# Kernel tuning notes

Hardware: AMD Instinct MI355X
Metric: run time of the kernel (lower is better)

## Reference

```python
"""Hybrid parallel-head-group decoder (HGRN2 | gated DeltaNet | Mamba-2 SSD | retention), one inference step over DEPTH layers.

Each layer: h = h + W_out[l] @ concat_g( gate_g * mixer_g(RMSNorm(h)) ), where all four head groups read columns of ONE
combined input projection W_in[l]. A final RMSNorm follows the last layer. 16 learned meta tokens are prepended to every
prompt sequence (positions 0..15) and dropped from y_prompt; sample sequences already hold them in their recurrent state.

Inputs:
  x_prompt       (BATCH, SEQ, D_MODEL)
  x_sample       (DEC_BATCH, DEC_SEQ, D_MODEL)      tokens at positions PAST_LEN .. PAST_LEN+DEC_SEQ-1
  state_hgrn     (DEPTH, DEC_BATCH, HG_HEADS, HEAD_DIM, HEAD_DIM)   HGRN2 state S (forget/key dim, value dim)
  state_gdn      (DEPTH, DEC_BATCH, GDN_HEADS, HEAD_DIM, HEAD_DIM)  gated-delta state S (key dim, value dim)
  state_gdn_conv (DEPTH, DEC_BATCH, CONV_W-1, GDN_CONV_DIM)         last CONV_W-1 pre-conv q/k/v rows
  state_ssd      (DEPTH, DEC_BATCH, SSD_HEADS, SSD_STATE, HEAD_DIM) SSD state h (state dim, head dim)
  state_ssd_conv (DEPTH, DEC_BATCH, CONV_W-1, SSD_CONV_DIM)         last CONV_W-1 pre-conv x/B/C rows
  state_ret      (DEPTH, DEC_BATCH, RET_HEADS, HEAD_DIM, HEAD_DIM)  retention state (key dim, value dim)
  followed by the weights (per-layer arrays stacked on a leading DEPTH axis).
Returns the tuple
  (y_prompt (BATCH, SEQ, D_MODEL), y_sample (DEC_BATCH, DEC_SEQ, D_MODEL),
   new_hgrn_p, new_gdn_p, new_gdn_conv_p, new_ssd_p, new_ssd_conv_p, new_ret_p,   shapes as the state inputs with BATCH
   new_hgrn_s, new_gdn_s, new_gdn_conv_s, new_ssd_s, new_ssd_conv_s, new_ret_s)   shapes as the state inputs (DEC_BATCH)
"""
import math
import jax, jax.numpy as jnp
from jax import lax
import numpy as np

D_MODEL = 1024
BATCH = 8
SEQ = 2048
DEPTH = 4
DEC_BATCH = 128
DEC_SEQ = 1
PAST_LEN = 16384

N_MIXERS = 4
MIX_W = D_MODEL
GROUP_W = MIX_W // N_MIXERS
HEAD_DIM = 64
HG_HEADS = GROUP_W // HEAD_DIM
GDN_HEADS = GROUP_W // HEAD_DIM
SSD_HEADS = GROUP_W // HEAD_DIM
RET_HEADS = GROUP_W // HEAD_DIM
SSD_GROUPS = 2
SSD_STATE = 128
CONV_W = 4
GDN_CONV_DIM = 3 * GROUP_W
SSD_CONV_DIM = GROUP_W + 2 * SSD_GROUPS * SSD_STATE
N_META = 16
CHUNK = 64
ROPE_BASE = 10000.0
EPS = 1e-6
TINY = 1e-30
DT_MIN = 1e-3
DT_MAX = 1e-1
QK_SCALE = HEAD_DIM ** -0.5
IN_SIZES = (GROUP_W, GROUP_W, GROUP_W, GROUP_W,
            GDN_CONV_DIM, GROUP_W, GDN_HEADS, GDN_HEADS,
            SSD_CONV_DIM, GROUP_W, SSD_HEADS,
            GROUP_W, GROUP_W, GROUP_W, GROUP_W)
IN_DIM = sum(IN_SIZES)
F32 = jnp.float32


def group_rms_norm(x, w, groups):
    b, t, width = x.shape
    xg = x.astype(F32).reshape(b, t, groups, width // groups)
    xg = xg * lax.rsqrt(jnp.mean(xg * xg, axis=-1, keepdims=True) + EPS)
    return xg.reshape(b, t, width) * w


def rms_norm(x, w):
    return group_rms_norm(x, w, 1)


def group_norm(x, w, bias, groups):
    b, t, width = x.shape
    xg = x.astype(F32).reshape(b, t, groups, width // groups)
    mu = jnp.mean(xg, axis=-1, keepdims=True)
    xc = xg - mu
    xg = xc * lax.rsqrt(jnp.mean(xc * xc, axis=-1, keepdims=True) + EPS)
    return xg.reshape(b, t, width) * w + bias


def l2_normalize(x):
    return x * lax.rsqrt(jnp.sum(x * x, axis=-1, keepdims=True) + EPS)


def to_heads(x, n):
    b, t, w = x.shape
    return x.reshape(b, t, n, w // n).transpose(0, 2, 1, 3)


def from_heads(o):
    b, h, t, d = o.shape
    return o.transpose(0, 2, 1, 3).reshape(b, t, h * d)


def to_chunks(a):
    b, h, t = a.shape[:3]
    return jnp.moveaxis(a.reshape(b, h, t // CHUNK, CHUNK, *a.shape[3:]), 2, 0)


def from_chunks(o):
    o = jnp.moveaxis(o, 0, 2)
    return o.reshape(o.shape[0], o.shape[1], -1, o.shape[-1])


def masked_exp(diff, mask):
    return jnp.where(mask, jnp.exp(jnp.where(mask, diff, 0.0)), 0.0)


def causal_conv(u, ctx, w, b=None):
    full = jnp.concatenate([ctx.astype(u.dtype), u], axis=1)
    y = lax.conv_general_dilated(full, w[:, None, :].astype(u.dtype), window_strides=(1,), padding='VALID',
                                 dimension_numbers=('NWC', 'WIO', 'NWC'), feature_group_count=u.shape[-1])
    if b is not None:
        y = y + b
    return y, full[:, full.shape[1] - (CONV_W - 1):]


def rotary(x, pos):
    half = x.shape[-1] // 2
    inv_freq = 1.0 / (ROPE_BASE ** jnp.linspace(0.0, 1.0, half, dtype=F32))
    ang = pos[:, None] * inv_freq[None, :]
    cos, sin = jnp.cos(ang), jnp.sin(ang)
    x1, x2 = x[..., :half], x[..., half:]
    return jnp.concatenate([x1 * cos - x2 * sin, x2 * cos + x1 * sin], axis=-1)


def chunk_scalar_decay(S, xs):
    q, k, v, g = xs
    c = g.shape[-1]
    G = jnp.cumsum(g, axis=-1)
    causal = jnp.tril(jnp.ones((c, c), bool))
    decay = masked_exp(G[..., :, None] - G[..., None, :], causal)
    scores = jnp.einsum('bhik,bhjk->bhij', q, k) * decay
    o = (jnp.einsum('bhij,bhjv->bhiv', scores, v)
         + jnp.einsum('bhik,bhkv->bhiv', q * jnp.exp(G)[..., None], S))
    g_last = G[..., -1:]
    S_new = (jnp.exp(g_last)[..., None] * S
             + jnp.einsum('bhjk,bhjv->bhkv', k * jnp.exp(g_last - G)[..., None], v))
    return S_new, o


def step_scalar_decay(S, xs):
    q, k, v, g = xs
    S = jnp.exp(g)[..., None, None] * S + k[..., :, None] * v[..., None, :]
    return S, jnp.einsum('bhk,bhkv->bhv', q, S)


def chunk_vector_decay(S, xs):
    q, k, v, g = xs
    c = g.shape[2]
    G = jnp.cumsum(g, axis=2)
    causal = jnp.tril(jnp.ones((c, c), bool))
    diff = G[:, :, :, None, :] - G[:, :, None, :, :]
    decay = masked_exp(diff, causal[:, :, None])
    scores = jnp.einsum('bhik,bhjk,bhijk->bhij', q, k, decay)
    o = (jnp.einsum('bhij,bhjv->bhiv', scores, v)
         + jnp.einsum('bhik,bhkv->bhiv', q * jnp.exp(G), S))
    g_last = G[:, :, -1]
    S_new = (jnp.exp(g_last)[..., None] * S
             + jnp.einsum('bhjk,bhjv->bhkv', k * jnp.exp(g_last[:, :, None] - G), v))
    return S_new, o


def step_vector_decay(S, xs):
    q, k, v, g = xs
    S = jnp.exp(g)[..., None] * S + k[..., :, None] * v[..., None, :]
    return S, jnp.einsum('bhk,bhkv->bhv', q, S)


def chunk_gated_delta(S, xs):
    q, k, v, g, beta = xs
    c = g.shape[-1]
    G = jnp.cumsum(g, axis=-1)
    causal = jnp.tril(jnp.ones((c, c), bool))
    strict = jnp.tril(jnp.ones((c, c), bool), -1)
    decay = masked_exp(G[..., :, None] - G[..., None, :], causal)
    m = jnp.where(strict, jnp.einsum('bhik,bhjk->bhij', k, k) * decay * beta[..., :, None], 0.0)
    lhs = jnp.eye(c, dtype=m.dtype) + m
    rhs = jnp.concatenate([v * beta[..., None], k * (beta * jnp.exp(G))[..., None]], axis=-1)
    sol = lax.linalg.triangular_solve(lhs, rhs, left_side=True, lower=True, unit_diagonal=True)
    dv = v.shape[-1]
    u = sol[..., :dv] - jnp.einsum('bhik,bhkv->bhiv', sol[..., dv:], S)
    qk = jnp.einsum('bhik,bhjk->bhij', q, k) * decay
    o = (jnp.einsum('bhik,bhkv->bhiv', q * jnp.exp(G)[..., None], S)
         + jnp.einsum('bhij,bhjv->bhiv', qk, u))
    g_last = G[..., -1:]
    S_new = (jnp.exp(g_last)[..., None] * S
             + jnp.einsum('bhjk,bhjv->bhkv', k * jnp.exp(g_last - G)[..., None], u))
    return S_new, o


def step_gated_delta(S, xs):
    q, k, v, g, beta = xs
    S = jnp.exp(g)[..., None, None] * S
    u = beta[..., None] * (v - jnp.einsum('bhk,bhkv->bhv', k, S))
    S = S + k[..., :, None] * u[..., None, :]
    return S, jnp.einsum('bhk,bhkv->bhv', q, S)


def run_mixer(chunk_fn, step_fn, args, S0, prompt):
    if prompt:
        S, o_meta = chunk_fn(S0, tuple(a[:, :, :N_META] for a in args))
        S, o = lax.scan(chunk_fn, S, tuple(to_chunks(a[:, :, N_META:]) for a in args))
        return S, jnp.concatenate([o_meta, from_chunks(o)], axis=2)
    S, o = lax.scan(step_fn, S0, tuple(jnp.moveaxis(a, 2, 0) for a in args))
    return S, jnp.moveaxis(o, 0, 2)


def mixer(hn, pos, w_in_l, lb, hgrn_norm_w_l, gdn_conv_w_l, gdn_a_log_l, gdn_dt_bias_l, gdn_norm_w_l,
          ssd_conv_w_l, ssd_conv_b_l, ssd_a_log_l, ssd_dt_bias_l, ssd_d_l, ssd_norm_w_l,
          ret_norm_w_l, ret_norm_b_l, w_out_l,
          s_hgrn, s_gdn, gdn_ctx, s_ssd, ssd_ctx, s_ret, prompt):
    bsz, t, _ = hn.shape
    proj = jnp.einsum('btd,de->bte', hn, w_in_l)
    offsets = [int(o) for o in np.cumsum(IN_SIZES)[:-1]]
    (a_q, a_f, a_i, a_z, b_qkv, b_z, b_a, b_b, c_xbc, c_z, c_dt,
     d_q, d_k, d_v, d_z) = jnp.split(proj, offsets, axis=-1)

    a_k = (1.0 - lb) * jax.nn.sigmoid(-a_f)
    log_f = jnp.log(jnp.maximum(lb + (1.0 - lb) * jax.nn.sigmoid(a_f), TINY))
    s_hgrn, o_a = run_mixer(chunk_vector_decay, step_vector_decay,
                            (to_heads(jax.nn.silu(a_q), HG_HEADS) * QK_SCALE, to_heads(a_k, HG_HEADS),
                             to_heads(a_i, HG_HEADS), to_heads(log_f, HG_HEADS)), s_hgrn, prompt)
    y_a = group_rms_norm(from_heads(o_a), hgrn_norm_w_l, HG_HEADS) * jax.nn.silu(a_z)

    b_conv, gdn_ctx = causal_conv(b_qkv, gdn_ctx, gdn_conv_w_l)
    b_q, b_k, b_v = jnp.split(jax.nn.silu(b_conv), 3, axis=-1)
    b_g = jnp.swapaxes(-jnp.exp(gdn_a_log_l) * jax.nn.softplus(b_a + gdn_dt_bias_l), 1, 2)
    b_beta = jnp.swapaxes(jax.nn.sigmoid(b_b), 1, 2)
    s_gdn, o_b = run_mixer(chunk_gated_delta, step_gated_delta,
                           (l2_normalize(to_heads(b_q, GDN_HEADS)) * QK_SCALE, l2_normalize(to_heads(b_k, GDN_HEADS)),
                            to_heads(b_v, GDN_HEADS), b_g, b_beta), s_gdn, prompt)
    y_b = group_rms_norm(from_heads(o_b), gdn_norm_w_l, GDN_HEADS) * jax.nn.silu(b_z)

    c_conv, ssd_ctx = causal_conv(c_xbc, ssd_ctx, ssd_conv_w_l, ssd_conv_b_l)
    c_x, c_b, c_c = jnp.split(jax.nn.silu(c_conv), [GROUP_W, GROUP_W + SSD_GROUPS * SSD_STATE], axis=-1)
    dt_h = jnp.swapaxes(jax.nn.softplus(c_dt + ssd_dt_bias_l), 1, 2)
    x_h = to_heads(c_x, SSD_HEADS)
    b_h = jnp.repeat(to_heads(c_b, SSD_GROUPS), SSD_HEADS // SSD_GROUPS, axis=1)
    c_h = jnp.repeat(to_heads(c_c, SSD_GROUPS), SSD_HEADS // SSD_GROUPS, axis=1)
    s_ssd, o_c = run_mixer(chunk_scalar_decay, step_scalar_decay,
                           (c_h, b_h, x_h * dt_h[..., None], dt_h * (-jnp.exp(ssd_a_log_l))[:, None]),
                           s_ssd, prompt)
    o_c = o_c + ssd_d_l[:, None, None] * x_h
    y_c = group_rms_norm(from_heads(o_c) * jax.nn.silu(c_z), ssd_norm_w_l, SSD_GROUPS)

    ret_log_decay = jnp.log1p(-jnp.exp2(-5.0 - jnp.arange(RET_HEADS, dtype=F32)))
    ret_g = jnp.broadcast_to(ret_log_decay[None, :, None], (bsz, RET_HEADS, t))
    s_ret, o_d = run_mixer(chunk_scalar_decay, step_scalar_decay,
                           (rotary(to_heads(d_q, RET_HEADS), pos), rotary(to_heads(d_k, RET_HEADS), pos) * QK_SCALE,
                            to_heads(d_v, RET_HEADS), ret_g), s_ret, prompt)
    y_d = group_norm(from_heads(o_d), ret_norm_w_l, ret_norm_b_l, RET_HEADS) * jax.nn.silu(d_z)

    y = jnp.concatenate([y_a, y_b, y_c, y_d], axis=-1)
    out = jnp.einsum('bte,ed->btd', y, w_out_l)
    return out, (s_hgrn, s_gdn, gdn_ctx, s_ssd, ssd_ctx, s_ret)


def zero_states(bsz):
    return (jnp.zeros((bsz, HG_HEADS, HEAD_DIM, HEAD_DIM), F32),
            jnp.zeros((bsz, GDN_HEADS, HEAD_DIM, HEAD_DIM), F32),
            jnp.zeros((bsz, CONV_W - 1, GDN_CONV_DIM), F32),
            jnp.zeros((bsz, SSD_HEADS, SSD_STATE, HEAD_DIM), F32),
            jnp.zeros((bsz, CONV_W - 1, SSD_CONV_DIM), F32),
            jnp.zeros((bsz, RET_HEADS, HEAD_DIM, HEAD_DIM), F32))


def stack_states(states, i, like):
    return jnp.stack([s[i] for s in states]).astype(like.dtype)


def setup_inputs(seed: int = 0) -> dict:
    key = jax.random.key(seed)
    ks = jax.random.split(key, 28)

    def nrm(k, shape, scale):
        return scale * jax.random.normal(k, shape, F32)

    def gain(k, shape):
        return 1.0 + 0.05 * jax.random.normal(k, shape, F32)

    def a_log(k, n):
        return jnp.log(jax.random.uniform(k, (DEPTH, n), F32, 1.0, 16.0))

    def dt_bias(k, n):
        dt = jnp.exp(jax.random.uniform(k, (DEPTH, n), F32, math.log(DT_MIN), math.log(DT_MAX)))
        return dt + jnp.log(-jnp.expm1(-dt))

    return {
        'x_prompt': nrm(ks[0], (BATCH, SEQ, D_MODEL), 1.0),
        'x_sample': nrm(ks[1], (DEC_BATCH, DEC_SEQ, D_MODEL), 1.0),
        'state_hgrn': nrm(ks[2], (DEPTH, DEC_BATCH, HG_HEADS, HEAD_DIM, HEAD_DIM), 0.5),
        'state_gdn': nrm(ks[3], (DEPTH, DEC_BATCH, GDN_HEADS, HEAD_DIM, HEAD_DIM), 0.5),
        'state_gdn_conv': nrm(ks[4], (DEPTH, DEC_BATCH, CONV_W - 1, GDN_CONV_DIM), 1.0),
        'state_ssd': nrm(ks[5], (DEPTH, DEC_BATCH, SSD_HEADS, SSD_STATE, HEAD_DIM), 0.5),
        'state_ssd_conv': nrm(ks[6], (DEPTH, DEC_BATCH, CONV_W - 1, SSD_CONV_DIM), 1.0),
        'state_ret': nrm(ks[7], (DEPTH, DEC_BATCH, RET_HEADS, HEAD_DIM, HEAD_DIM), 2.0),
        'meta_tokens': nrm(ks[8], (N_META, D_MODEL), 1.0),
        'norm_w': gain(ks[9], (DEPTH, D_MODEL)),
        'w_in': nrm(ks[10], (DEPTH, D_MODEL, IN_DIM), D_MODEL ** -0.5),
        'hgrn_lb_logits': nrm(ks[11], (DEPTH, GROUP_W), 0.5),
        'hgrn_norm_w': gain(ks[12], (DEPTH, GROUP_W)),
        'gdn_conv_w': nrm(ks[13], (DEPTH, CONV_W, GDN_CONV_DIM), CONV_W ** -0.5),
        'gdn_a_log': a_log(ks[14], GDN_HEADS),
        'gdn_dt_bias': dt_bias(ks[15], GDN_HEADS),
        'gdn_norm_w': gain(ks[16], (DEPTH, GROUP_W)),
        'ssd_conv_w': nrm(ks[17], (DEPTH, CONV_W, SSD_CONV_DIM), CONV_W ** -0.5),
        'ssd_conv_b': nrm(ks[18], (DEPTH, SSD_CONV_DIM), 0.02),
        'ssd_a_log': a_log(ks[19], SSD_HEADS),
        'ssd_dt_bias': dt_bias(ks[20], SSD_HEADS),
        'ssd_d': gain(ks[21], (DEPTH, SSD_HEADS)),
        'ssd_norm_w': gain(ks[22], (DEPTH, GROUP_W)),
        'ret_norm_w': gain(ks[23], (DEPTH, GROUP_W)),
        'ret_norm_b': nrm(ks[24], (DEPTH, GROUP_W), 0.02),
        'w_out': nrm(ks[25], (DEPTH, MIX_W, D_MODEL), MIX_W ** -0.5),
        'final_norm_w': gain(ks[26], (D_MODEL,)),
    }


def reference(x_prompt, x_sample, state_hgrn, state_gdn, state_gdn_conv, state_ssd, state_ssd_conv, state_ret,
              meta_tokens, norm_w, w_in, hgrn_lb_logits, hgrn_norm_w, gdn_conv_w, gdn_a_log, gdn_dt_bias, gdn_norm_w,
              ssd_conv_w, ssd_conv_b, ssd_a_log, ssd_dt_bias, ssd_d, ssd_norm_w, ret_norm_w, ret_norm_b,
              w_out, final_norm_w):
    bsz = x_prompt.shape[0]
    lb_w = jax.nn.softmax(hgrn_lb_logits.astype(F32), axis=0)
    lb_all = jnp.maximum(jnp.cumsum(lb_w, axis=0) - lb_w[0], 0.0)

    meta = jnp.broadcast_to(meta_tokens.astype(F32)[None], (bsz, N_META, D_MODEL))
    hp = jnp.concatenate([meta, x_prompt.astype(F32)], axis=1)
    hs = x_sample.astype(F32)
    pos_p = jnp.arange(hp.shape[1], dtype=F32)
    pos_s = PAST_LEN + jnp.arange(hs.shape[1], dtype=F32)

    st_p, st_s = [], []
    for l in range(DEPTH):
        lw = (w_in[l], lb_all[l], hgrn_norm_w[l], gdn_conv_w[l], gdn_a_log[l], gdn_dt_bias[l], gdn_norm_w[l],
              ssd_conv_w[l], ssd_conv_b[l], ssd_a_log[l], ssd_dt_bias[l], ssd_d[l], ssd_norm_w[l],
              ret_norm_w[l], ret_norm_b[l], w_out[l])
        dp, sp = mixer(rms_norm(hp, norm_w[l]), pos_p, *lw, *zero_states(bsz), True)
        hp = hp + dp
        past = tuple(a[l].astype(F32) for a in (state_hgrn, state_gdn, state_gdn_conv,
                                                 state_ssd, state_ssd_conv, state_ret))
        ds, ss = mixer(rms_norm(hs, norm_w[l]), pos_s, *lw, *past, False)
        hs = hs + ds
        st_p.append(sp)
        st_s.append(ss)

    y_prompt = rms_norm(hp[:, N_META:], final_norm_w).astype(x_prompt.dtype)
    y_sample = rms_norm(hs, final_norm_w).astype(x_sample.dtype)
    return (y_prompt, y_sample,
            stack_states(st_p, 0, state_hgrn), stack_states(st_p, 1, state_gdn),
            stack_states(st_p, 2, state_gdn_conv), stack_states(st_p, 3, state_ssd),
            stack_states(st_p, 4, state_ssd_conv), stack_states(st_p, 5, state_ret),
            stack_states(st_s, 0, state_hgrn), stack_states(st_s, 1, state_gdn),
            stack_states(st_s, 2, state_gdn_conv), stack_states(st_s, 3, state_ssd),
            stack_states(st_s, 4, state_ssd_conv), stack_states(st_s, 5, state_ret))
```

## Files before the change

kernel.hip:

```cpp
#include <hip/hip_runtime.h>
#include <hip/hip_cooperative_groups.h>
#include <cstdio>
#include <cstdint>

#define LAS __attribute__((address_space(3)))
typedef unsigned short bf16_t;
typedef short bf16x8 __attribute__((ext_vector_type(8)));
typedef float f32x4 __attribute__((ext_vector_type(4)));
typedef unsigned u32x4 __attribute__((ext_vector_type(4)));
typedef unsigned u32x2 __attribute__((ext_vector_type(2)));

constexpr int DM = 1024, NB = 8, SEQ = 2048, DEPTH = 4, DECB = 128, NMETA = 16, TP = SEQ + NMETA;
constexpr int MP = NB * TP;
constexpr int MROWS = MP + DECB;
constexpr int IN_DIM = 4108, NBIG = 4096, NSM = 12;
constexpr int PASTLEN = 16384;
constexpr float EPSF = 1e-6f;
constexpr int PC_AQ = 0, PC_AF = 256, PC_AI = 512, PC_AZ = 768, PC_BQKV = 1024, PC_BZ = 1792, PC_CXBC = 2048, PC_CZ = 2816, PC_DQ = 3072, PC_DK = 3328, PC_DV = 3584, PC_DZ = 3840;

constexpr size_t WS_BAR = 0;
constexpr size_t WS_WINT = 16384;
constexpr size_t WS_WOUTT = WS_WINT + (size_t)NBIG * DM * 2;
constexpr size_t WS_WSM = WS_WOUTT + (size_t)DM * DM * 2;
constexpr size_t WS_LB = WS_WSM + (size_t)DEPTH * NSM * DM * 4;
constexpr size_t WS_ROT = WS_LB + (size_t)DEPTH * 256 * 4;
constexpr size_t ROT_BYTES = ((size_t)(TP + 1) * 64 * 4 + 255) / 256 * 256;
constexpr size_t WS_H = WS_ROT + ROT_BYTES;
constexpr size_t WS_HB = WS_H + (size_t)MROWS * DM * 4;
constexpr size_t WS_RS = WS_HB + (size_t)MROWS * DM * 2;
constexpr size_t WS_PSM = WS_RS + (size_t)MROWS * 4;
constexpr size_t WS_PROJ = WS_PSM + (size_t)MROWS * NSM * 4;
constexpr size_t WS_Y = WS_PROJ + (size_t)MROWS * NBIG * 2;
constexpr size_t WS_E = WS_Y + (size_t)MROWS * DM * 2;
constexpr size_t WS_END = WS_E + (size_t)NB * 33 * 4 * 41728;

constexpr size_t O_YP = 0;
constexpr size_t O_YS = O_YP + (size_t)NB * SEQ * DM;
constexpr size_t O_HGRN_P = O_YS + (size_t)DECB * DM;
constexpr size_t O_GDN_P = O_HGRN_P + (size_t)DEPTH * NB * 4 * 64 * 64;
constexpr size_t O_GCONV_P = O_GDN_P + (size_t)DEPTH * NB * 4 * 64 * 64;
constexpr size_t O_SSD_P = O_GCONV_P + (size_t)DEPTH * NB * 3 * 768;
constexpr size_t O_SCONV_P = O_SSD_P + (size_t)DEPTH * NB * 4 * 128 * 64;
constexpr size_t O_RET_P = O_SCONV_P + (size_t)DEPTH * NB * 3 * 768;
constexpr size_t O_HGRN_S = O_RET_P + (size_t)DEPTH * NB * 4 * 64 * 64;
constexpr size_t O_GDN_S = O_HGRN_S + (size_t)DEPTH * DECB * 4 * 64 * 64;
constexpr size_t O_GCONV_S = O_GDN_S + (size_t)DEPTH * DECB * 4 * 64 * 64;
constexpr size_t O_SSD_S = O_GCONV_S + (size_t)DEPTH * DECB * 3 * 768;
constexpr size_t O_SCONV_S = O_SSD_S + (size_t)DEPTH * DECB * 4 * 128 * 64;
constexpr size_t O_RET_S = O_SCONV_S + (size_t)DEPTH * DECB * 3 * 768;
constexpr size_t O_END = O_RET_S + (size_t)DEPTH * DECB * 4 * 64 * 64;

struct Params {
    const float* x_prompt; const float* x_sample;
    const float* st_hgrn; const float* st_gdn; const float* st_gconv; const float* st_ssd; const float* st_sconv; const float* st_ret;
    const float* meta; const float* norm_w; const float* w_in; const float* lb_logits; const float* hgrn_norm_w;
    const float* gdn_conv_w; const float* gdn_a_log; const float* gdn_dt_bias; const float* gdn_norm_w;
    const float* ssd_conv_w; const float* ssd_conv_b; const float* ssd_a_log; const float* ssd_dt_bias; const float* ssd_d; const float* ssd_norm_w;
    const float* ret_norm_w; const float* ret_norm_b; const float* w_out; const float* final_norm_w;
    float* out; unsigned char* ws;
};

__device__ __forceinline__ float bf2f(bf16_t b) { return __uint_as_float(((unsigned)b) << 16); }
__device__ __forceinline__ bf16_t f2bf(float f) { unsigned u = __float_as_uint(f); u += 0x7FFFu + ((u >> 16) & 1u); return (bf16_t)(u >> 16); }
__device__ __forceinline__ unsigned pack_bf2(float lo, float hi) { return (unsigned)f2bf(lo) | ((unsigned)f2bf(hi) << 16); }
__device__ __forceinline__ float sigmoid_f(float x) { return __builtin_amdgcn_rcpf(1.0f + __expf(-x)); }
__device__ __forceinline__ float silu_f(float x) { return x * __builtin_amdgcn_rcpf(1.0f + __expf(-x)); }
__device__ __forceinline__ float softplus_f(float x) { return x > 20.0f ? x : log1pf(__expf(x)); }
__device__ __forceinline__ void lds_barrier() { asm volatile("s_waitcnt lgkmcnt(0)" ::: "memory"); __builtin_amdgcn_s_barrier(); asm volatile("" ::: "memory"); }
__device__ __forceinline__ int opaque_tid() { int t = threadIdx.x; asm volatile("" : "+v"(t)); return t; }
__device__ __forceinline__ float lane_xor(float v, int k, int lane) { return __int_as_float(__builtin_amdgcn_ds_bpermute((lane ^ k) << 2, __float_as_int(v))); }
__device__ __forceinline__ float lane_up(float v, int k, int lane) { return __int_as_float(__builtin_amdgcn_ds_bpermute(((lane - k) & 63) << 2, __float_as_int(v))); }
template <int CTRL> __device__ __forceinline__ float dpp_mov(float v) { return __int_as_float(__builtin_amdgcn_update_dpp(0, __float_as_int(v), CTRL, 0xf, 0xf, true)); }
__device__ __forceinline__ float sum4(float v) { v += dpp_mov<0xB1>(v); v += dpp_mov<0x4E>(v); return v; }
__device__ __forceinline__ float sum8(float v) { v = sum4(v); v += dpp_mov<0x141>(v); return v; }
__device__ __forceinline__ float sum16(float v) { v = sum8(v); v += dpp_mov<0x140>(v); return v; }
__device__ __forceinline__ float wave_sum(float v, int lane) { v = sum16(v); v += lane_xor(v, 16, lane); v += lane_xor(v, 32, lane); return v; }


#define XB_TMO      128
#define XB_XCNT(j)  (256  + 64 * (j))
#define XB_XSUB(j)  (1280 + 64 * (j))
#define XB_XGEN(j)  (2304 + 64 * (j))
#define XB_TOP      3328
#define XB_TOPGEN   3392
#define XCD_BAR_WORDS 3456
#define XB_SPIN_CAP (1u << 22)
__device__ __forceinline__ unsigned xb_ld(unsigned* p)              { return __hip_atomic_load(p, __ATOMIC_RELAXED, __HIP_MEMORY_SCOPE_AGENT); }
__device__ __forceinline__ unsigned xb_add(unsigned* p, unsigned v) { return __hip_atomic_fetch_add(p, v, __ATOMIC_RELAXED, __HIP_MEMORY_SCOPE_AGENT); }
__device__ __forceinline__ unsigned xb_xcc_id() { return (unsigned)__builtin_amdgcn_s_getreg((3 << 11) | 20) & 0xFu; }
#define XB_SPIN(cond, bar) do { unsigned _sp = 0; while (cond) { __builtin_amdgcn_s_sleep(1); \
    if ((++_sp & 255u) == 0u) { if (xb_ld(&(bar)[XB_TMO])) break; if (_sp > XB_SPIN_CAP) { atomicAdd(&(bar)[XB_TMO], 1u); break; } } } } while (0)
struct XcdBarrier { unsigned* bar; unsigned x; volatile LAS unsigned* st; };
__device__ __forceinline__ XcdBarrier xcd_barrier_post(unsigned* bar, volatile LAS unsigned* st) {
    XcdBarrier b; b.bar = bar; b.x = xb_xcc_id(); b.st = st;
    if (threadIdx.x == 0) (void)xb_add(&bar[XB_XCNT(b.x)], 1u);
    return b;
}
__device__ __forceinline__ void xcd_barrier_complete(unsigned* bar, unsigned x, unsigned& nloc, unsigned& nx) {
    const unsigned G = gridDim.x * gridDim.y * gridDim.z;
    unsigned sum, cnt, mine, sp = 0u;
    for (;;) {
        sum = 0u; cnt = 0u; mine = 0u;
#pragma unroll
        for (unsigned j = 0; j < 16; ++j) { const unsigned c = xb_ld(&bar[XB_XCNT(j)]); sum += c; cnt += (c > 0u) ? 1u : 0u; mine = (j == x) ? c : mine; }
        if (sum == G) break;
        __builtin_amdgcn_s_sleep(1);
        if ((++sp & 255u) == 0u) { if (xb_ld(&bar[XB_TMO])) break; if (sp > XB_SPIN_CAP) { atomicAdd(&bar[XB_TMO], 1u); break; } }
    }
    nloc = mine > 0u ? mine : 1u; nx = cnt > 0u ? cnt : 1u;
}
__device__ __forceinline__ void xcd_barrier(const XcdBarrier& b0) {
    asm volatile("s_waitcnt vmcnt(0)" ::: "memory");
    __syncthreads();
    if (threadIdx.x == 0) {
        XcdBarrier b = b0; { unsigned x = xb_xcc_id(); asm volatile("" : "+s"(x)); b.x = x; }
        unsigned* bar = b.bar;
        __builtin_amdgcn_s_waitcnt(0);
        unsigned nloc = b.st[0], nx = b.st[1];
        if (nloc == 0u) { xcd_barrier_complete(bar, b.x, nloc, nx); b.st[0] = nloc; b.st[1] = nx; }
        const unsigned old = xb_add(&bar[XB_XSUB(b.x)], 1u);
        const unsigned gen = old / nloc;
        if (old + 1u == (gen + 1u) * nloc) {
            __builtin_amdgcn_fence(__ATOMIC_RELEASE, "agent");
            asm volatile("s_waitcnt vmcnt(0)" ::: "memory");
            const unsigned og = xb_add(&bar[XB_TOP], 1u);
            const unsigned tg = og / nx;
            if (og + 1u == (tg + 1u) * nx) xb_add(&bar[XB_TOPGEN], 1u);
            else XB_SPIN(xb_ld(&bar[XB_TOPGEN]) == tg, bar);
            __builtin_amdgcn_fence(__ATOMIC_ACQUIRE, "agent");
            xb_add(&bar[XB_XGEN(b.x)], 1u);
            asm volatile("s_waitcnt vmcnt(0)" ::: "memory");
        } else {
            XB_SPIN(xb_ld(&bar[XB_XGEN(b.x)]) == gen, bar);
            __builtin_amdgcn_fence(__ATOMIC_ACQUIRE, "agent");
            asm volatile("s_waitcnt vmcnt(0)" ::: "memory");
        }
    }
    __syncthreads();
}

constexpr int FLAG_WORD0 = 3600;
__device__ __forceinline__ void flag_publish(unsigned* flag) {
    asm volatile("s_waitcnt vmcnt(0)" ::: "memory"); __syncthreads();
    if (threadIdx.x == 0) { __builtin_amdgcn_fence(__ATOMIC_RELEASE, "agent"); asm volatile("s_waitcnt vmcnt(0)" ::: "memory"); (void)xb_add(flag, 1u); }
}
__device__ __forceinline__ void flag_wait(unsigned* flag, unsigned target, unsigned* bar) {
    if (threadIdx.x == 0) { XB_SPIN(xb_ld(flag) < target, bar); __builtin_amdgcn_fence(__ATOMIC_ACQUIRE, "agent"); asm volatile("s_waitcnt vmcnt(0)" ::: "memory"); }
    __syncthreads();
}

namespace pg8 {
constexpr int BM = 256, BK = 64, HALF = 128, HTB = HALF * BK * 2, STAGE_BYTES = 8 * HTB, NXCD = 8, WGM = 8;
__host__ __device__ __forceinline__ int lds_byte(int r, int c) { const int st = (r >> 4) * 2 + (c >> 5), rr = r & 15, cc = c & 31, ob = rr * 64 + cc * 2; return st * 1024 + (ob ^ (((ob >> 9) & 1) << 5)); }
__host__ __device__ __forceinline__ void stage_rc(int b, int& R, int& C) { const int st = b / 1024, sb = b % 1024, swz = sb ^ (((sb >> 9) & 1) << 5); R = (st >> 1) * 16 + swz / 64; C = (st & 1) * 32 + (swz % 64) / 2; }
__host__ __device__ __forceinline__ int perm32(int rho) { const int n = rho >> 4, i = rho & 15; return 8 * (i >> 2) + 4 * n + (i & 3); }
struct Unit { int pm, pn; };
struct Gemm { const bf16_t* A; const bf16_t* Bt; int M, N, K; };
struct StaticOrder {
    int nM, nN, nwg, G, c;
    __host__ __device__ void init(int M, int N, int G_, int c_) { nM = M / BM; nN = N / BM; nwg = nM * nN; G = G_; c = c_; }
    __host__ __device__ bool next(int i, Unit& u) const {
        const long L = (long)i * G + c; if (L >= nwg) return false;
        int wgid = (int)L; { const int q = nwg / NXCD, r = nwg % NXCD, xcd = wgid % NXCD, off = wgid / NXCD; wgid = (xcd < r ? xcd * (q + 1) : r * (q + 1) + (xcd - r) * q) + off; }
        const int nig = WGM * nN, gid = wgid / nig, fm = gid * WGM, gsz = (nM - fm) < WGM ? (nM - fm) : WGM;
        u.pm = fm + ((wgid % nig) % gsz); u.pn = (wgid % nig) / gsz; return true;
    }
    __device__ __forceinline__ void a_ready(const Unit&) const {}
    __device__ __forceinline__ void done(const Unit&) const {}
};
typedef float f32x2_t __attribute__((ext_vector_type(2)));
typedef __bf16 bf16x2n_t __attribute__((ext_vector_type(2)));
struct OneUnit { int pm, pn;
    __device__ __forceinline__ bool next(int i, Unit& u) const { if (i) return false; u.pm = pm; u.pn = pn; return true; }
    __device__ __forceinline__ void a_ready(const Unit&) const {}
    __device__ __forceinline__ void done(const Unit&) const {}
};
__device__ __forceinline__ unsigned cvt_pk_bf16(float lo, float hi) { const f32x2_t f = {lo, hi}; return __builtin_bit_cast(unsigned, __builtin_convertvector(f, bf16x2n_t)); }

struct EpiProj {
    static constexpr bool PERM = true, AFTER_DRAIN = false;
    bf16_t* O; int ldc; const float* rs;
    __device__ __forceinline__ void operator()(const f32x4 (&acc)[2][2][4][2], const Unit& u, int wr, int wc, int fr, int fq) const {
        const int row0 = u.pm * BM + wr * 64 + fr; const int col0 = u.pn * BM + wc * 32 + 8 * fq;
#pragma unroll
        for (int ai = 0; ai < 2; ++ai)
#pragma unroll
            for (int m = 0; m < 4; ++m) { const int row = row0 + ai * HALF + m * 16; const float s = rs[row]; bf16_t* rowp = O + (size_t)row * ldc + col0;
#pragma unroll
                for (int bj = 0; bj < 2; ++bj) { const f32x4 v0 = acc[ai][bj][m][0] * s, v1 = acc[ai][bj][m][1] * s;
                    u32x4 w; w.x = cvt_pk_bf16(v0[0], v0[1]); w.y = cvt_pk_bf16(v0[2], v0[3]); w.z = cvt_pk_bf16(v1[0], v1[1]); w.w = cvt_pk_bf16(v1[2], v1[3]);
                    *(u32x4*)(rowp + bj * HALF) = w; } }
    }
};
struct EpiResid {
    static constexpr bool PERM = false, AFTER_DRAIN = false;
    float* C; int ldc;
    __device__ __forceinline__ void operator()(const f32x4 (&acc)[2][2][4][2], const Unit& u, int wr, int wc, int fr, int fq) const {
        const int row0 = u.pm * BM + wr * 64 + fr, col0 = u.pn * BM + wc * 32 + 4 * fq;
#pragma unroll
        for (int ai = 0; ai < 2; ++ai)
#pragma unroll
            for (int m = 0; m < 4; ++m) { float* rowp = C + (size_t)(row0 + ai * HALF + m * 16) * ldc + col0;
#pragma unroll
                for (int bj = 0; bj < 2; ++bj)
#pragma unroll
                    for (int n = 0; n < 2; ++n) { f32x4* p = (f32x4*)(rowp + bj * HALF + n * 16); *p = *p + acc[ai][bj][m][n]; } }
    }
};

template <class Epi, class Sched>
__device__ __forceinline__ void gemm_phase(LAS unsigned char* lds, const Gemm g, const Sched& S, const Epi& E) {
    const int tid = opaque_tid(), wid = __builtin_amdgcn_readfirstlane(tid >> 6), lane = tid & 63, wr = wid >> 2, wc = wid & 3, fr = lane & 15, fq = lane >> 4;
    const int K = g.K, nt = K / BK;
    unsigned voffA[2], voffB[2];
#pragma unroll
    for (int i = 0; i < 2; ++i) { int R, C; stage_rc(tid * 16 + i * 8192, R, C); const int Rb = Epi::PERM ? ((R & ~31) + perm32(R & 31)) : R;
        voffA[i] = (unsigned)(R * K + C) * 2u; voffB[i] = (unsigned)(Rb * K + C) * 2u; }
    const size_t kstep = (size_t)(BK * 2);
    const size_t hstep = (size_t)HALF * K * 2;
    const size_t tstep = 2 * hstep;
    const unsigned ldsw = (unsigned)wid * 1024u;
    const int aoff = lds_byte(wr * 64 + fr, fq * 8), boff = lds_byte(wc * 32 + fr, fq * 8);
#define PG8_SA(b, h) (((b) * 2 + (h)) * HTB)
#define PG8_SB(b, h) ((4 + (b) * 2 + (h)) * HTB)
#define PG8_STAGE(bufoff, gbase, voff) do { _Pragma("unroll") for (int _i = 0; _i < 2; ++_i) \
        __builtin_amdgcn_global_load_lds((const unsigned*)((const char*)(gbase) + (voff)[_i]), (LAS unsigned*)(lds + (bufoff) + ldsw + _i * 8192), 16, 0, 0); } while (0)
#define PG8_LDA(dst, b, h) do { _Pragma("unroll") for (int m = 0; m < 4; ++m) _Pragma("unroll") for (int k = 0; k < 2; ++k) dst[m][k] = *(const LAS bf16x8*)(lds + PG8_SA(b, h) + aoff + m * 2048 + k * 1024); } while (0)
#define PG8_LDB(dst, b, h) do { _Pragma("unroll") for (int n = 0; n < 2; ++n) _Pragma("unroll") for (int k = 0; k < 2; ++k) dst[n][k] = *(const LAS bf16x8*)(lds + PG8_SB(b, h) + boff + n * 2048 + k * 1024); } while (0)
#define PG8_MMA(ai, bj, At, Bt) do { __builtin_amdgcn_s_setprio(1); _Pragma("unroll") for (int m = 0; m < 4; ++m) _Pragma("unroll") for (int n = 0; n < 2; ++n) _Pragma("unroll") for (int k = 0; k < 2; ++k) \
        acc[ai][bj][m][n] = __builtin_amdgcn_mfma_f32_16x16x32_bf16(Bt[n][k], At[m][k], acc[ai][bj][m][n], 0, 0, 0); __builtin_amdgcn_s_setprio(0); } while (0)
#define PG8_WAIT_V(n) asm volatile("s_waitcnt vmcnt(" #n ")" ::: "memory")
#define PG8_WAIT_L(n) asm volatile("s_waitcnt lgkmcnt(" #n ")" ::: "memory")
#define PG8_BAR __builtin_amdgcn_s_barrier()
#define PG8_SCHED __builtin_amdgcn_sched_barrier(0)
    Unit cur, nxt; int ui = 0;
    if (!S.next(0, cur)) return;
    f32x4 acc[2][2][4][2];
#pragma unroll
    for (int a = 0; a < 2; ++a)
#pragma unroll
        for (int b = 0; b < 2; ++b)
#pragma unroll
            for (int m = 0; m < 4; ++m)
#pragma unroll
                for (int n = 0; n < 2; ++n) acc[a][b][m][n] = (f32x4){0.f, 0.f, 0.f, 0.f};
    bf16x8 At[4][2], B0[2][2], B1[2][2];
    const char* cA = (const char*)g.A + (size_t)cur.pm * tstep; const char* cB = (const char*)g.Bt + (size_t)cur.pn * tstep;
    S.a_ready(cur);
    PG8_STAGE(PG8_SB(0, 0), cB, voffB); PG8_STAGE(PG8_SA(0, 0), cA, voffA); PG8_STAGE(PG8_SB(0, 1), cB + hstep, voffB); PG8_STAGE(PG8_SA(0, 1), cA + hstep, voffA);
    if (wr == 1) PG8_BAR;
    PG8_WAIT_V(4); PG8_BAR;
    PG8_STAGE(PG8_SB(1, 0), cB + kstep, voffB); PG8_STAGE(PG8_SA(1, 0), cA + kstep, voffA); PG8_STAGE(PG8_SB(1, 1), cB + hstep + kstep, voffB);
    PG8_WAIT_V(6); PG8_BAR;
    for (;;) {
        const bool has_next = S.next(ui + 1, nxt);
        const char* nA = has_next ? (const char*)g.A + (size_t)nxt.pm * tstep : cA; const char* nB = has_next ? (const char*)g.Bt + (size_t)nxt.pn * tstep : cB;
        for (int t = 0; t < nt; t += 2) {
            const bool last = (t == nt - 2);
            const char* a1 = cA + (size_t)(t + 1) * kstep;
            const char* a2 = last ? nA : cA + (size_t)(t + 2) * kstep; const char* b2 = last ? nB : cB + (size_t)(t + 2) * kstep;
            const char* a3 = a2 + kstep; const char* b3 = b2 + kstep;
            if (last && has_next) S.a_ready(nxt);
            PG8_LDB(B0, 0, 0); PG8_SCHED; PG8_LDA(At, 0, 0); PG8_STAGE(PG8_SA(1, 1), a1 + hstep, voffA);
            PG8_WAIT_L(8); PG8_BAR; PG8_WAIT_L(0); PG8_MMA(0, 0, At, B0); PG8_BAR; PG8_SCHED;
            PG8_LDB(B1, 0, 1); PG8_STAGE(PG8_SB(0, 0), b2, voffB);
            PG8_BAR; PG8_WAIT_L(0); PG8_MMA(0, 1, At, B1); PG8_BAR;
            PG8_LDA(At, 0, 1); PG8_STAGE(PG8_SA(0, 0), a2, voffA);
            PG8_BAR; PG8_WAIT_L(0); PG8_MMA(1, 0, At, B0); PG8_BAR; PG8_SCHED;
            PG8_STAGE(PG8_SB(0, 1), b2 + hstep, voffB);
            PG8_WAIT_V(6); PG8_BAR; PG8_MMA(1, 1, At, B1); PG8_BAR;
            PG8_LDB(B0, 1, 0); PG8_SCHED; PG8_LDA(At, 1, 0); PG8_STAGE(PG8_SA(0, 1), a2 + hstep, voffA);
            PG8_WAIT_L(8); PG8_BAR; PG8_WAIT_L(0); PG8_MMA(0, 0, At, B0); PG8_BAR; PG8_SCHED;
            PG8_LDB(B1, 1, 1); PG8_STAGE(PG8_SB(1, 0), b3, voffB);
            PG8_BAR; PG8_WAIT_L(0); PG8_MMA(0, 1, At, B1); PG8_BAR;
            PG8_LDA(At, 1, 1); PG8_STAGE(PG8_SA(1, 0), a3, voffA);
            PG8_BAR; PG8_WAIT_L(0); PG8_MMA(1, 0, At, B0); PG8_BAR; PG8_SCHED;
            PG8_STAGE(PG8_SB(1, 1), b3 + hstep, voffB);
            PG8_WAIT_V(6); PG8_BAR; PG8_MMA(1, 1, At, B1); PG8_BAR;
        }
        if constexpr (!Epi::AFTER_DRAIN) { E(acc, cur, wr, wc, fr, fq); S.done(cur); }
        if (!has_next) break;
#pragma unroll
        for (int a = 0; a < 2; ++a)
#pragma unroll
            for (int b = 0; b < 2; ++b)
#pragma unroll
                for (int m = 0; m < 4; ++m)
#pragma unroll
                    for (int n = 0; n < 2; ++n) acc[a][b][m][n] = (f32x4){0.f, 0.f, 0.f, 0.f};
        cur = nxt; cA = nA; cB = nB; ++ui;
    }
    PG8_WAIT_V(0);
    if (wr == 0) PG8_BAR;
    PG8_BAR;
#undef PG8_SA
#undef PG8_SB
#undef PG8_STAGE
#undef PG8_LDA
#undef PG8_LDB
#undef PG8_MMA
#undef PG8_WAIT_V
#undef PG8_WAIT_L
#undef PG8_BAR
#undef PG8_SCHED
}
}

__device__ __forceinline__ int win_col(int n) { return n < 2048 ? n : (n < 3072 ? n + 8 : n + 12); }
__device__ __forceinline__ int win_smcol(int j) { return j < 8 ? 2048 + j : 3080 + (j - 8); }

__device__ __forceinline__ void convert_weights(const Params& p, int l_in, int l_out, LAS float* tile  , int tid, int blk, int nblk) {
    const int tiles_in = l_in >= 0 ? 64 * 16 : 0, tiles_out = l_out >= 0 ? 16 * 16 : 0;
    for (int t = blk; t < tiles_in + tiles_out; t += nblk) {
        const float* src; bf16_t* dst; int ld, n0, k0; const float* scale;
        if (t < tiles_in) { n0 = (t / 16) * 64; k0 = (t % 16) * 64; src = p.w_in + (size_t)l_in * DM * IN_DIM + win_col(n0); ld = IN_DIM; dst = (bf16_t*)(p.ws + WS_WINT); scale = p.norm_w + l_in * DM; }
        else { const int r = t - tiles_in; n0 = (r / 16) * 64; k0 = (r % 16) * 64; src = p.w_out + (size_t)l_out * DM * DM + n0; ld = DM; dst = (bf16_t*)(p.ws + WS_WOUTT); scale = nullptr; }
        __syncthreads();
#pragma unroll
        for (int n_ = 0; n_ < 8; ++n_) { const int e = tid + 512 * n_; const int kk = e >> 6, nn = e & 63; float v = src[(size_t)(k0 + kk) * ld + nn]; if (scale) v *= scale[k0 + kk]; tile[kk * 65 + nn] = v; }
        __syncthreads();
#pragma unroll
        for (int n_ = 0; n_ < 4; ++n_) { const int e = tid + 512 * n_; const int nn = e >> 5, kp = (e & 31) * 2; const unsigned w = pack_bf2(tile[kp * 65 + nn], tile[(kp + 1) * 65 + nn]);
            *(unsigned*)(dst + (size_t)(n0 + nn) * DM + k0 + kp) = w; }
    }
    __syncthreads();
}

__device__ void ph_prep(const Params& p_in, LAS unsigned char* lds_in, int blk, int nblk) {
    Params p = p_in; asm volatile("" : "+s"(p.ws), "+s"(p.out));
    LAS unsigned char* lds = lds_in; asm volatile("" : "+s"(lds));

    const int tid = opaque_tid();
    LAS float* tile = (LAS float*)lds;
    convert_weights(p, 0, 0, tile, tid, blk, nblk);
    for (int e = blk * 512 + tid; e < DEPTH * NSM * DM; e += nblk * 512) { const int l = e / (NSM * DM), r = e % (NSM * DM), j = r / DM, k = r % DM;
        ((float*)(p.ws + WS_WSM))[e] = p.w_in[(size_t)l * DM * IN_DIM + (size_t)k * IN_DIM + win_smcol(j)] * p.norm_w[l * DM + k]; }
    for (int c = blk * 512 + tid; c < 256; c += nblk * 512) { float lg[DEPTH], mx = -1e30f;
#pragma unroll
        for (int l = 0; l < DEPTH; ++l) { lg[l] = p.lb_logits[l * 256 + c]; mx = fmaxf(mx, lg[l]); }
        float s = 0.f;
#pragma unroll
        for (int l = 0; l < DEPTH; ++l) { lg[l] = expf(lg[l] - mx); s += lg[l]; }
        float cum = 0.f; const float w0 = lg[0] / s;
#pragma unroll
        for (int l = 0; l < DEPTH; ++l) { cum += lg[l] / s; ((float*)(p.ws + WS_LB))[l * 256 + c] = fmaxf(cum - w0, 0.f); } }
    for (int e = blk * 512 + tid; e < (TP + 1) * 32; e += nblk * 512) { const int pi = e >> 5, i = e & 31; const double pos = pi < TP ? (double)pi : (double)PASTLEN;
        const float invf = (float)(1.0 / pow(10000.0, (double)((float)i / 31.0f)));
        const double rev = pos * (double)invf * 0.15915494309189535; const float fr = (float)(rev - rint(rev));
        ((float*)(p.ws + WS_ROT))[e * 2 + 0] = __builtin_amdgcn_cosf(fr); ((float*)(p.ws + WS_ROT))[e * 2 + 1] = __builtin_amdgcn_sinf(fr); }
    float* h = (float*)(p.ws + WS_H);
    for (int e = blk * 512 + tid; e < MROWS * (DM / 4); e += nblk * 512) { const int row = e >> 8, c4 = (e & 255) * 4; const float* src;
        if (row < MP) { const int b = row / TP, t = row % TP; src = t < NMETA ? p.meta + t * DM : p.x_prompt + ((size_t)b * SEQ + (t - NMETA)) * DM; } else src = p.x_sample + (size_t)(row - MP) * DM;
        *(f32x4*)(h + (size_t)row * DM + c4) = *(const f32x4*)(src + c4); }
}

constexpr int MMAIN = 16384;
__device__ __forceinline__ void out_tail(const Params& p, int layer, LAS unsigned char* lds, int blk) {
    pg8::Gemm g{(const bf16_t*)(p.ws + WS_Y), (const bf16_t*)(p.ws + WS_WOUTT), MROWS, DM, DM};
    pg8::OneUnit S{MMAIN / 256, blk};
    pg8::EpiResid E{(float*)(p.ws + WS_H), DM};
    pg8::gemm_phase<pg8::EpiResid, pg8::OneUnit>(lds, g, S, E);
    flag_publish((unsigned*)(p.ws + WS_BAR) + FLAG_WORD0 + 2 * layer);
}
__device__ void ph_rownorm(const Params& p_in, int layer, LAS unsigned char* lds_in, int blk, int nblk) {
    Params p = p_in; asm volatile("" : "+s"(p.ws), "+s"(p.out));
    LAS unsigned char* lds = lds_in; asm volatile("" : "+s"(lds));
    const bool has_tail = layer > 0;
    if (has_tail && blk < 4) out_tail(p, layer - 1, lds, blk);

    const int tid = opaque_tid(), wid = tid >> 6, lane = tid & 63;
    const float* h = (const float*)(p.ws + WS_H); bf16_t* hb = (bf16_t*)(p.ws + WS_HB); float* rs = (float*)(p.ws + WS_RS); float* psm = (float*)(p.ws + WS_PSM);
    const float* wsm = (const float*)(p.ws + WS_WSM) + (size_t)layer * NSM * DM;
    for (int pass = 0; pass < 2; ++pass) {
    if (pass == 1 && has_tail) flag_wait((unsigned*)(p.ws + WS_BAR) + FLAG_WORD0 + 2 * (layer - 1), 4u, (unsigned*)(p.ws + WS_BAR));
    const int nb0 = has_tail ? nblk - 4 : nblk, b0 = has_tail ? blk - 4 : blk;
    const int r_lo = pass == 0 ? (b0 >= 0 ? b0 * 8 + wid : MMAIN) : MMAIN + blk * 8 + wid, r_hi = pass == 0 ? MMAIN : MROWS, r_st = (pass == 0 ? nb0 : nblk) * 8;
    for (int row = r_lo; row < r_hi; row += r_st) {
        f32x4 v[4]; float ss = 0.f;
#pragma unroll
        for (int j = 0; j < 4; ++j) { v[j] = *(const f32x4*)(h + (size_t)row * DM + j * 256 + lane * 4); ss += v[j][0] * v[j][0] + v[j][1] * v[j][1] + v[j][2] * v[j][2] + v[j][3] * v[j][3]; }
        ss = wave_sum(ss, lane); const float r = rsqrtf(ss * (1.0f / DM) + EPSF);
#pragma unroll
        for (int j = 0; j < 4; ++j) { u32x2 w; w.x = pack_bf2(v[j][0], v[j][1]); w.y = pack_bf2(v[j][2], v[j][3]); *(u32x2*)(hb + (size_t)row * DM + j * 256 + lane * 4) = w; }
        float mine = 0.f;
        for (int q = 0; q < NSM; ++q) { float d = 0.f;
#pragma unroll
            for (int j = 0; j < 4; ++j) { const f32x4 w = *(const f32x4*)(wsm + q * DM + j * 256 + lane * 4); d += v[j][0] * w[0] + v[j][1] * w[1] + v[j][2] * w[2] + v[j][3] * w[3]; }
            d = wave_sum(d, lane); if (lane == q) mine = d * r; }
        if (lane < NSM) psm[(size_t)row * NSM + lane] = mine;
        if (lane == 0) rs[row] = r;
    }
    }
}

__device__ void ph_gemm_in(const Params& p_in, int layer, LAS unsigned char* lds_in, int blk, int nblk) {
    Params p = p_in; asm volatile("" : "+s"(p.ws), "+s"(p.out));
    LAS unsigned char* lds = lds_in; asm volatile("" : "+s"(lds));

    pg8::Gemm g{(const bf16_t*)(p.ws + WS_HB), (const bf16_t*)(p.ws + WS_WINT), MROWS, NBIG, DM};
    pg8::StaticOrder S; S.init(MROWS, NBIG, nblk, blk);
    pg8::EpiProj E{(bf16_t*)(p.ws + WS_PROJ), NBIG, (const float*)(p.ws + WS_RS)};
    pg8::gemm_phase<pg8::EpiProj, pg8::StaticOrder>(lds, g, S, E);
}
__device__ void ph_gemm_out(const Params& p_in, int layer, LAS unsigned char* lds_in, int blk, int nblk) {
    Params p = p_in; asm volatile("" : "+s"(p.ws), "+s"(p.out));
    LAS unsigned char* lds = lds_in; asm volatile("" : "+s"(lds));

    pg8::Gemm g{(const bf16_t*)(p.ws + WS_Y), (const bf16_t*)(p.ws + WS_WOUTT), MMAIN, DM, DM};
    pg8::StaticOrder S; S.init(MMAIN, DM, nblk, blk);
    pg8::EpiResid E{(float*)(p.ws + WS_H), DM};
    pg8::gemm_phase<pg8::EpiResid, pg8::StaticOrder>(lds, g, S, E);
}

constexpr int TB = 16;
struct MixLds {
    static constexpr int QS = 0, KS = QS + TB * 128, VS = KS + TB * 128, DS = VS + TB * 128, ZS = DS + TB * 128, XS = ZS + TB * 128, OS = XS + TB * 128, BS = OS + TB * 128, SC = BS + TB * 2, END = SC + TB * 2;
};

struct SeqInfo { int row0, T, dec, b; };
__device__ __forceinline__ SeqInfo seq_info(int s) { SeqInfo q; if (s < NB) { q.row0 = s * TP; q.T = TP; q.dec = 0; q.b = s; } else { q.row0 = MP + (s - NB); q.T = 1; q.dec = 1; q.b = s - NB; } return q; }

__device__ __forceinline__ float preconv(const bf16_t* proj, const SeqInfo& q, int t, int col, const float* ctx  , int ch) {
    if (t >= 0) return bf2f(proj[(size_t)(q.row0 + t) * NBIG + col]);
    return ctx ? ctx[(3 + t) * 768 + ch] : 0.f;
}

template <int DK, int NV, bool DELTA, bool VECDEC>
__device__ __forceinline__ void recur_batch(float (&S)[DK / (64 / NV)], LAS float* L, int nb, int wid, int lane) {
    constexpr int KQ = 64 / NV, KR = DK / KQ, DVT = 8 * NV;
    const int kq = lane / NV, vv = lane % NV, vcol = wid * NV + vv, hh = vcol >> 6;
    for (int t = 0; t < nb; ++t) {
        float kk[KR], qq[KR];
#pragma unroll
        for (int i = 0; i < KR; ++i) { kk[i] = L[MixLds::KS + t * 128 + kq * KR + i]; qq[i] = L[MixLds::QS + t * 128 + kq * KR + i]; }
        const float v = L[MixLds::VS + t * 128 + vcol];
        if (DELTA) {
            const float dec = L[MixLds::DS + t * 128 + hh]; float pk = 0.f;
#pragma unroll
            for (int i = 0; i < KR; ++i) { S[i] *= dec; pk += kk[i] * S[i]; }
#pragma unroll
            for (int o = NV; o < 64; o <<= 1) pk += lane_xor(pk, o, lane);
            const float u = L[MixLds::BS + t] * (v - pk);
#pragma unroll
            for (int i = 0; i < KR; ++i) S[i] += kk[i] * u;
        } else if (VECDEC) {
#pragma unroll
            for (int i = 0; i < KR; ++i) S[i] = L[MixLds::DS + t * 128 + kq * KR + i] * S[i] + kk[i] * v;
        } else {
            const float dec = L[MixLds::DS + t * 128 + hh];
#pragma unroll
            for (int i = 0; i < KR; ++i) S[i] = dec * S[i] + kk[i] * v;
        }
        float po = 0.f;
#pragma unroll
        for (int i = 0; i < KR; ++i) po += qq[i] * S[i];
#pragma unroll
        for (int o = NV; o < 64; o <<= 1) po += lane_xor(po, o, lane);
        if (kq == 0) L[MixLds::OS + t * 128 + vcol] = po;
    }
    (void)DVT;
}

template <int MIX>
__device__ void mixer_item(const Params& p, int layer, int s, int hu  , LAS float* L) {
    constexpr int DK = MIX == 2 ? 128 : 64, NV = MIX == 2 ? 16 : 8, KQ = 64 / NV, KR = DK / KQ, DVT = 8 * NV;
    const int tid = opaque_tid(), wid = tid >> 6, lane = tid & 63;
    const SeqInfo q = seq_info(s);
    const bf16_t* proj = (const bf16_t*)(p.ws + WS_PROJ); const float* psm = (const float*)(p.ws + WS_PSM); bf16_t* y = (bf16_t*)(p.ws + WS_Y);
    const float* lb = (const float*)(p.ws + WS_LB) + layer * 256; const float* rot = (const float*)(p.ws + WS_ROT);
    const int kq = lane / NV, vv = lane % NV, vcol = wid * NV + vv, hh = vcol >> 6;
    const int head = MIX == 2 ? hu * 2 + hh : hu;
    const float* ctx = nullptr; const float* cw = nullptr;
    if (MIX == 1) { cw = p.gdn_conv_w + (size_t)layer * 4 * 768; if (q.dec) ctx = p.st_gconv + ((size_t)layer * DECB + q.b) * 3 * 768; }
    if (MIX == 2) { cw = p.ssd_conv_w + (size_t)layer * 4 * 768; if (q.dec) ctx = p.st_sconv + ((size_t)layer * DECB + q.b) * 3 * 768; }
    float S[KR];
    {
        const float* st = MIX == 0 ? p.st_hgrn : MIX == 1 ? p.st_gdn : MIX == 2 ? p.st_ssd : p.st_ret;
#pragma unroll
        for (int i = 0; i < KR; ++i) S[i] = q.dec ? st[(((size_t)layer * DECB + q.b) * 4 + head) * DK * 64 + (size_t)(kq * KR + i) * 64 + (vcol & 63)] : 0.f;
    }
    float hc0 = 0.f, hc1 = 0.f;
    if (MIX == 1) { hc0 = -__expf(p.gdn_a_log[layer * 4 + hu]); hc1 = p.gdn_dt_bias[layer * 4 + hu]; }
    if (MIX == 3) { hc0 = 1.0f - exp2f(-5.0f - (float)hu); }

    for (int t0 = 0; t0 < q.T; t0 += TB) {
        const int nb = min(TB, q.T - t0);
        __syncthreads();
        if (MIX == 0) {
            for (int e = tid; e < nb * 64; e += 512) { const int t = e >> 6, d = e & 63, c = hu * 64 + d; const bf16_t* pr = proj + (size_t)(q.row0 + t0 + t) * NBIG;
                const float aq = bf2f(pr[PC_AQ + c]), af = bf2f(pr[PC_AF + c]), ai = bf2f(pr[PC_AI + c]), az = bf2f(pr[PC_AZ + c]), l_ = lb[c];
                L[MixLds::QS + t * 128 + d] = silu_f(aq) * 0.125f; L[MixLds::KS + t * 128 + d] = (1.0f - l_) * sigmoid_f(-af); L[MixLds::DS + t * 128 + d] = l_ + (1.0f - l_) * sigmoid_f(af);
                L[MixLds::VS + t * 128 + d] = ai; L[MixLds::ZS + t * 128 + d] = az; }
        } else if (MIX == 1) {
            for (int e = tid; e < nb * 192; e += 512) { const int t = e / 192, r = e % 192, part = r >> 6, d = r & 63, ch = part * 256 + hu * 64 + d, col = PC_BQKV + ch; const int tt = t0 + t;
                float a = 0.f;
#pragma unroll
                for (int j = 0; j < 4; ++j) a += cw[j * 768 + ch] * preconv(proj, q, tt - 3 + j, col, ctx, ch);
                a = silu_f(a);
                L[(part == 0 ? MixLds::QS : part == 1 ? MixLds::KS : MixLds::VS) + t * 128 + d] = a; }
            for (int e = tid; e < nb * 64; e += 512) { const int t = e >> 6, d = e & 63; L[MixLds::ZS + t * 128 + d] = bf2f(proj[(size_t)(q.row0 + t0 + t) * NBIG + PC_BZ + hu * 64 + d]); }
            if (tid < nb) { const float* ps = psm + (size_t)(q.row0 + t0 + tid) * NSM; const float g = hc0 * softplus_f(ps[hu] + hc1);
                L[MixLds::DS + tid * 128 + 0] = __expf(g); L[MixLds::BS + tid] = sigmoid_f(ps[4 + hu]); }
            __syncthreads();
            if (tid < nb * 2) { const int t = tid >> 1, which = tid & 1; const LAS float* src = L + (which ? MixLds::KS : MixLds::QS) + t * 128; float ss = 0.f;
                for (int d = 0; d < 64; ++d) ss += src[d] * src[d];
                L[MixLds::SC + tid] = rsqrtf(ss + EPSF) * (which ? 1.0f : 0.125f); }
            __syncthreads();
            for (int e = tid; e < nb * 128; e += 512) { const int t = e >> 7, r = e & 127, which = r >> 6, d = r & 63; L[(which ? MixLds::KS : MixLds::QS) + t * 128 + d] *= L[MixLds::SC + t * 2 + which]; }
        } else if (MIX == 2) {
            if (tid < nb * 2) { const int t = tid >> 1, h2 = tid & 1, hd = hu * 2 + h2; const float dt = softplus_f(psm[(size_t)(q.row0 + t0 + t) * NSM + 8 + hd] + p.ssd_dt_bias[layer * 4 + hd]);
                L[MixLds::BS + tid] = dt; L[MixLds::DS + t * 128 + h2] = __expf(-dt * __expf(p.ssd_a_log[layer * 4 + hd])); }
            __syncthreads();
            for (int e = tid; e < nb * 384; e += 512) { const int t = e / 384, r = e % 384, part = r >> 7, j = r & 127, ch = part * 256 + hu * 128 + j, col = PC_CXBC + ch; const int tt = t0 + t;
                float a = p.ssd_conv_b[layer * 768 + ch];
#pragma unroll
                for (int jj = 0; jj < 4; ++jj) a += cw[jj * 768 + ch] * preconv(proj, q, tt - 3 + jj, col, ctx, ch);
                a = silu_f(a);
                if (part == 0) { L[MixLds::XS + t * 128 + j] = a; L[MixLds::VS + t * 128 + j] = a * L[MixLds::BS + t * 2 + (j >> 6)]; }
                else if (part == 1) L[MixLds::KS + t * 128 + j] = a; else L[MixLds::QS + t * 128 + j] = a; }
            for (int e = tid; e < nb * 128; e += 512) { const int t = e >> 7, j = e & 127; L[MixLds::ZS + t * 128 + j] = bf2f(proj[(size_t)(q.row0 + t0 + t) * NBIG + PC_CZ + hu * 128 + j]); }
        } else {
            for (int e = tid; e < nb * 32; e += 512) { const int t = e >> 5, i = e & 31; const bf16_t* pr = proj + (size_t)(q.row0 + t0 + t) * NBIG; const int pidx = q.dec ? TP : (t0 + t);
                const float cs = rot[(pidx * 32 + i) * 2], sn = rot[(pidx * 32 + i) * 2 + 1];
                const float q1 = bf2f(pr[PC_DQ + hu * 64 + i]), q2 = bf2f(pr[PC_DQ + hu * 64 + 32 + i]), k1 = bf2f(pr[PC_DK + hu * 64 + i]), k2 = bf2f(pr[PC_DK + hu * 64 + 32 + i]);
                L[MixLds::QS + t * 128 + i] = q1 * cs - q2 * sn; L[MixLds::QS + t * 128 + 32 + i] = q2 * cs + q1 * sn;
                L[MixLds::KS + t * 128 + i] = (k1 * cs - k2 * sn) * 0.125f; L[MixLds::KS + t * 128 + 32 + i] = (k2 * cs + k1 * sn) * 0.125f; }
            for (int e = tid; e < nb * 64; e += 512) { const int t = e >> 6, d = e & 63; const bf16_t* pr = proj + (size_t)(q.row0 + t0 + t) * NBIG;
                L[MixLds::VS + t * 128 + d] = bf2f(pr[PC_DV + hu * 64 + d]); L[MixLds::ZS + t * 128 + d] = bf2f(pr[PC_DZ + hu * 64 + d]); }
            if (tid < nb) L[MixLds::DS + tid * 128] = hc0;
        }
        __syncthreads();
        recur_batch<DK, NV, MIX == 1, MIX == 0>(S, L, nb, wid, lane);
        __syncthreads();
        for (int t = wid; t < nb; t += 8) {
            const size_t yrow = (size_t)(q.row0 + t0 + t) * DM;
            if (MIX == 0 || MIX == 1) { const float o = L[MixLds::OS + t * 128 + lane]; const float ms = wave_sum(o * o, lane) * (1.0f / 64.0f);
                const float w = (MIX == 0 ? p.hgrn_norm_w : p.gdn_norm_w)[layer * 256 + hu * 64 + lane];
                y[yrow + (MIX == 0 ? 0 : 256) + hu * 64 + lane] = f2bf(o * rsqrtf(ms + EPSF) * w * silu_f(L[MixLds::ZS + t * 128 + lane])); }
            else if (MIX == 2) { float u[2]; float ss = 0.f;
#pragma unroll
                for (int r = 0; r < 2; ++r) { const int j = lane + 64 * r; const float o = L[MixLds::OS + t * 128 + j] + p.ssd_d[layer * 4 + hu * 2 + r] * L[MixLds::XS + t * 128 + j]; u[r] = o * silu_f(L[MixLds::ZS + t * 128 + j]); ss += u[r] * u[r]; }
                const float sc = rsqrtf(wave_sum(ss, lane) * (1.0f / 128.0f) + EPSF);
#pragma unroll
                for (int r = 0; r < 2; ++r) { const int j = lane + 64 * r; y[yrow + 512 + hu * 128 + j] = f2bf(u[r] * sc * p.ssd_norm_w[layer * 256 + hu * 128 + j]); } }
            else { const float o = L[MixLds::OS + t * 128 + lane]; const float mu = wave_sum(o, lane) * (1.0f / 64.0f); const float dv = o - mu; const float var = wave_sum(dv * dv, lane) * (1.0f / 64.0f);
                const int c = hu * 64 + lane;
                y[yrow + 768 + c] = f2bf((dv * rsqrtf(var + EPSF) * p.ret_norm_w[layer * 256 + c] + p.ret_norm_b[layer * 256 + c]) * silu_f(L[MixLds::ZS + t * 128 + lane])); }
        }
    }
    {
        float* so = p.out + (q.dec ? (MIX == 0 ? O_HGRN_S : MIX == 1 ? O_GDN_S : MIX == 2 ? O_SSD_S : O_RET_S) : (MIX == 0 ? O_HGRN_P : MIX == 1 ? O_GDN_P : MIX == 2 ? O_SSD_P : O_RET_P));
        const int nbt = q.dec ? DECB : NB;
#pragma unroll
        for (int i = 0; i < KR; ++i) so[(((size_t)layer * nbt + q.b) * 4 + head) * DK * 64 + (size_t)(kq * KR + i) * 64 + (vcol & 63)] = S[i];
    }
    if (MIX == 1 || MIX == 2) {
        float* co = p.out + (q.dec ? (MIX == 1 ? O_GCONV_S : O_SCONV_S) : (MIX == 1 ? O_GCONV_P : O_SCONV_P)) + ((size_t)layer * (q.dec ? DECB : NB) + q.b) * 3 * 768;
        const int nch = MIX == 1 ? 192 : 384;
        for (int e = tid; e < 3 * nch; e += 512) { const int r = e / nch, c = e % nch; int ch;
            if (MIX == 1) ch = (c >> 6) * 256 + hu * 64 + (c & 63); else ch = (c >> 7) * 256 + hu * 128 + (c & 127);
            co[r * 768 + ch] = preconv(proj, q, q.T - 3 + r, (MIX == 1 ? PC_BQKV : PC_CXBC) + ch, ctx, ch); }
    }
    (void)DVT;
}

constexpr int NCHUNK = 33;
constexpr int LDP = 72;
constexpr int LDP2 = 136;
constexpr int OSP = 68;
typedef short bf16x4 __attribute__((ext_vector_type(4)));
__device__ __forceinline__ f32x4 mfma16(bf16x8 a, bf16x8 b, f32x4 c) { return __builtin_amdgcn_mfma_f32_16x16x32_bf16(a, b, c, 0, 0, 0); }
__device__ __forceinline__ float fexp2(float x) { return __builtin_amdgcn_exp2f(x); }
__device__ __forceinline__ bf16x8 frag_ld(const LAS bf16_t* t, int pitch, int row, int col) { return *(const LAS bf16x8*)(t + row * pitch + col); }
__device__ __forceinline__ bf16x8 frag_ld_perm(const LAS bf16_t* t, int pitch, int row, int k0, int q) {
    const bf16x4 lo = *(const LAS bf16x4*)(t + row * pitch + k0 + 4 * q), hi = *(const LAS bf16x4*)(t + row * pitch + k0 + 16 + 4 * q);
    return __builtin_shufflevector(lo, hi, 0, 1, 2, 3, 4, 5, 6, 7);
}
__device__ __forceinline__ bf16x8 pack_acc2(const f32x4& a, const f32x4& b) {
    u32x4 w; w.x = pg8::cvt_pk_bf16(a[0], a[1]); w.y = pg8::cvt_pk_bf16(a[2], a[3]); w.z = pg8::cvt_pk_bf16(b[0], b[1]); w.w = pg8::cvt_pk_bf16(b[2], b[3]);
    return __builtin_bit_cast(bf16x8, w);
}
__device__ __forceinline__ void st_bf4(LAS bf16_t* dst, const f32x4& v) { u32x2 w; w.x = pg8::cvt_pk_bf16(v[0], v[1]); w.y = pg8::cvt_pk_bf16(v[2], v[3]); *(LAS u32x2*)dst = w; }
__device__ __forceinline__ void unpack_bf8(const u32x4& w, float* a) { const unsigned x[4] = {w.x, w.y, w.z, w.w};
#pragma unroll
    for (int k = 0; k < 4; ++k) { a[2 * k] = __uint_as_float(x[k] << 16); a[2 * k + 1] = __uint_as_float(x[k] & 0xffff0000u); } }
__device__ __forceinline__ u32x4 pack_bf8(const float* a) { u32x4 w; w.x = pg8::cvt_pk_bf16(a[0], a[1]); w.y = pg8::cvt_pk_bf16(a[2], a[3]); w.z = pg8::cvt_pk_bf16(a[4], a[5]); w.w = pg8::cvt_pk_bf16(a[6], a[7]); return w; }

constexpr size_t HR_QF = 0, HR_OI = 8192, HR_DS = 16384, HR_VEC = 24576, HR_UNIT = 25088;
constexpr size_t SS_QF = 0, SS_HEAD = 16384  , SS_VEC = 65536  , SS_UNIT = 66560;
constexpr size_t GD_U = 0, GD_W = 8192, GD_Q = 16384, GD_P = 24576, GD_K = 32768, GD_VEC = 40960, GD_UNIT = 41728;
constexpr size_t YOFF_R = 37748736;
static_assert((size_t)NB * NCHUNK * 2 * SS_UNIT <= YOFF_R && YOFF_R + (size_t)NB * NCHUNK * 4 * HR_UNIT <= (size_t)NB * SEQ * DM * 4 && (size_t)NB * NCHUNK * 4 * HR_UNIT <= (size_t)MROWS * DM * 2 && (size_t)NB * NCHUNK * 4 * GD_UNIT == WS_END - WS_E, "scratch map");
__device__ __forceinline__ unsigned char* rec_hgrn(const Params& p, int b, int c, int h) { return p.ws + WS_HB + (size_t)((b * NCHUNK + c) * 4 + h) * HR_UNIT; }
__device__ __forceinline__ unsigned char* rec_ret(const Params& p, int b, int c, int h) { return (unsigned char*)(p.out + O_YP) + YOFF_R + (size_t)((b * NCHUNK + c) * 4 + h) * HR_UNIT; }
__device__ __forceinline__ unsigned char* rec_gdn(const Params& p, int b, int c, int h) { return p.ws + WS_E + (size_t)((b * NCHUNK + c) * 4 + h) * GD_UNIT; }
__device__ __forceinline__ unsigned char* rec_ssd(const Params& p, int b, int c, int g) { return (unsigned char*)(p.out + O_YP) + (size_t)((b * NCHUNK + c) * 2 + g) * SS_UNIT; }
__device__ __forceinline__ bf16x8 frag_scale(const bf16x8& f, const float (&sc)[8]) { const u32x4 w = __builtin_bit_cast(u32x4, f); float a[8]; unpack_bf8(w, a);
#pragma unroll
    for (int e = 0; e < 8; ++e) a[e] *= sc[e];
    return __builtin_bit_cast(bf16x8, pack_bf8(a)); }
__device__ __forceinline__ void st_acc_bf4(unsigned char* dst, const f32x4& v) { u32x2 w; w.x = pg8::cvt_pk_bf16(v[0], v[1]); w.y = pg8::cvt_pk_bf16(v[2], v[3]); *(u32x2*)dst = w; }
__device__ __forceinline__ f32x4 ld_acc_bf4(const unsigned char* src) { const u32x2 w = *(const u32x2*)src; return (f32x4){__uint_as_float(w.x << 16), __uint_as_float(w.x & 0xffff0000u), __uint_as_float(w.y << 16), __uint_as_float(w.y & 0xffff0000u)}; }

template <int NR> struct Raw192 {
    static constexpr int NP = NR * 24, PPT = (NP + 511) / 512;
    u32x4 pc[PPT]; float sv[2];
    __device__ __forceinline__ void load(const bf16_t* projb, int tfirst, int col0, int col1, int col2, int tid) {
#pragma unroll
        for (int k = 0; k < PPT; ++k) { const int id = min(tid + 512 * k, NP - 1), row = id / 24, seg = id % 24, part = seg >> 3, t = tfirst + row;
            const u32x4 v = *(const u32x4*)(projb + (size_t)max(t, 0) * NBIG + (part == 0 ? col0 : part == 1 ? col1 : col2) + (seg & 7) * 8);
            pc[k] = t >= 0 ? v : (u32x4){0u, 0u, 0u, 0u}; }
    }
    __device__ __forceinline__ void to_lds(LAS bf16_t* T  , int tid) const {
#pragma unroll
        for (int k = 0; k < PPT; ++k) { const int id = tid + 512 * k; if (id < NP) *(LAS u32x4*)(T + (id / 24) * 192 + (id % 24) * 8) = pc[k]; }
    }
};
__device__ __forceinline__ void unit_bch(int v, int& b, int& c, int& h) { b = v / (NCHUNK * 4); c = (v >> 2) % NCHUNK; h = v & 3; }

struct RetRaw { Raw192<64> q; u32x4 rt[2];
    __device__ __forceinline__ void load(const Params& p, int v, int tid) { int b, c, h; unit_bch(v, b, c, h); const int t0 = 64 * c - 48;
        q.load((const bf16_t*)(p.ws + WS_PROJ) + (size_t)(b * TP) * NBIG, t0, PC_DQ + h * 64, PC_DK + h * 64, PC_DV + h * 64, tid);
#pragma unroll
        for (int k = 0; k < 2; ++k) { const int id = tid + 512 * k, row = id >> 4, sg = id & 15; rt[k] = *(const u32x4*)((const float*)(p.ws + WS_ROT) + (size_t)max(t0 + row, 0) * 64 + sg * 4); } }
};
struct RetLds { static constexpr int QS = 0, KS = QS + 64 * LDP * 2, KT = KS + 64 * LDP * 2, VT = KT + 64 * LDP * 2, VH = VT + 64 * LDP * 2, PS = VH + 64 * LDP * 2, RAW = PS + 64 * LDP * 2, ROT = RAW + 64 * 192 * 2, END = ROT + 64 * 64 * 4; };
__device__ void ret_pre_unit(const Params& p, int layer, int v_this, int v_next, RetRaw& RR, LAS unsigned char* lds) {
    int b, c, hu; unit_bch(v_this, b, c, hu);
    const int tid = opaque_tid(), wid = tid >> 6, lane = tid & 63, fq = lane >> 4, fc = lane & 15;
    LAS bf16_t* Qs = (LAS bf16_t*)(lds + RetLds::QS); LAS bf16_t* Ks = (LAS bf16_t*)(lds + RetLds::KS); LAS bf16_t* KT = (LAS bf16_t*)(lds + RetLds::KT);
    LAS bf16_t* VT = (LAS bf16_t*)(lds + RetLds::VT); LAS bf16_t* VH = (LAS bf16_t*)(lds + RetLds::VH); LAS bf16_t* Ps = (LAS bf16_t*)(lds + RetLds::PS);
    LAS bf16_t* RawT = (LAS bf16_t*)(lds + RetLds::RAW); LAS float* RotT = (LAS float*)(lds + RetLds::ROT);
    const float lg2 = log2f(1.0f - exp2f(-5.0f - (float)hu));
    const int i0 = c == 0 ? 48 : 0, nlast = 64 - i0;
    unsigned char* rec = rec_ret(p, b, c, hu);
    lds_barrier();
    RR.q.to_lds(RawT, tid);
#pragma unroll
    for (int k = 0; k < 2; ++k) *(LAS u32x4*)(RotT + (tid + 512 * k) * 4) = RR.rt[k];
    if (v_next >= 0) RR.load(p, v_next, tid);
    lds_barrier();
#pragma unroll
    for (int n_ = 0; n_ < 4; ++n_) { const int e = tid + 512 * n_; const int i = e >> 5, d = e & 31; float qa, qb, ka, kb;
        { const LAS bf16_t* pr = RawT + i * 192; const float cs = RotT[i * 64 + 2 * d], sn = RotT[i * 64 + 2 * d + 1];
            const float q1 = bf2f(pr[d]), q2 = bf2f(pr[32 + d]), k1 = bf2f(pr[64 + d]), k2 = bf2f(pr[96 + d]);
            const float mk = i >= i0 ? 1.0f : 0.0f;
            qa = (q1 * cs - q2 * sn) * mk; qb = (q2 * cs + q1 * sn) * mk; ka = (k1 * cs - k2 * sn) * (0.125f * mk); kb = (k2 * cs + k1 * sn) * (0.125f * mk); }
        Qs[i * LDP + d] = f2bf(qa); Qs[i * LDP + 32 + d] = f2bf(qb); Ks[i * LDP + d] = f2bf(ka); Ks[i * LDP + 32 + d] = f2bf(kb);
        KT[d * LDP + i] = f2bf(ka); KT[(d + 32) * LDP + i] = f2bf(kb); }
#pragma unroll
    for (int n_ = 0; n_ < 8; ++n_) { const int e = tid + 512 * n_; const int i = e >> 6, d = e & 63;
        float v = bf2f(RawT[i * 192 + 128 + d]); v = i >= i0 ? v : 0.f; const float vh = v * fexp2((float)(63 - i) * lg2);
        VT[d * LDP + i] = f2bf(v); VH[d * LDP + i] = f2bf(vh); }
    lds_barrier();
#pragma unroll
    for (int tt = 0; tt < 2; ++tt) { const int t = wid * 2 + tt, I = t >> 2, J = t & 3; f32x4 acc = (f32x4){0.f, 0.f, 0.f, 0.f};
        if (J <= I) {
#pragma unroll
            for (int s = 0; s < 2; ++s) acc = mfma16(frag_ld(Ks, LDP, 16 * J + fc, 32 * s + 8 * fq), frag_ld(Qs, LDP, 16 * I + fc, 32 * s + 8 * fq), acc); }
        const int i = 16 * I + fc;
#pragma unroll
        for (int r = 0; r < 4; ++r) { const int j = 16 * J + 4 * fq + r; acc[r] = (j <= i && j >= i0) ? acc[r] * fexp2((float)(i - j) * lg2) : 0.f; }
        st_bf4(Ps + i * LDP + 16 * J + 4 * fq, acc); }
    lds_barrier();
    { const int w = wid & 3; bf16x8 bb[2];
#pragma unroll
        for (int s = 0; s < 2; ++s) bb[s] = frag_ld(wid < 4 ? VT : VH, LDP, 16 * w + fc, 32 * s + 8 * fq);
        const LAS bf16_t* At = wid < 4 ? Ps : KT; unsigned char* dst = rec + (wid < 4 ? HR_OI : HR_DS);
#pragma unroll
        for (int m = 0; m < 4; ++m) { f32x4 acc = (f32x4){0.f, 0.f, 0.f, 0.f};
#pragma unroll
            for (int s = 0; s < 2; ++s) acc = mfma16(frag_ld(At, LDP, 16 * m + fc, 32 * s + 8 * fq), bb[s], acc);
            st_acc_bf4(dst + ((size_t)(w * 4 + m) * 64 + lane) * 8, acc); }
        { const float eg = fexp2((float)max(16 * (wid >> 1) + fc - i0 + 1, 0) * lg2); const float sc[8] = {eg, eg, eg, eg, eg, eg, eg, eg};
            *(bf16x8*)(rec + HR_QF + ((size_t)wid * 64 + lane) * 16) = frag_scale(frag_ld_perm(Qs, LDP, 16 * (wid >> 1) + fc, 32 * (wid & 1), fq), sc); }
        if (tid < 64) { float* gv = (float*)(rec + HR_VEC); gv[64 + tid] = fexp2((float)nlast * lg2); } }
}

struct HgLds { static constexpr int LS = 0  , KR = LS + 16384  , QR = KR + 16384  , QT = QR + 16384, QH = QT + 64 * LDP * 2, KT = QH + 64 * LDP * 2  ,
    KHT = KT + 160 * LDP * 2, VT = KHT + 64 * LDP * 2, PS = VT + 64 * LDP * 2, AV = PS + 64 * LDP * 2, RAW = AV + 256, END = RAW + 64 * 192 * 2; };
struct HgRaw { Raw192<64> q;
    __device__ __forceinline__ void load(const Params& p, int v, int tid) { int b, c, h; unit_bch(v, b, c, h);
        q.load((const bf16_t*)(p.ws + WS_PROJ) + (size_t)(b * TP) * NBIG, 64 * c - 48, PC_AQ + h * 64, PC_AF + h * 64, PC_AI + h * 64, tid); }
};
__device__ void hgrn_pre_unit(const Params& p, int layer, int v_this, int v_next, HgRaw& RR, LAS unsigned char* lds) {
    int b, c, hu; unit_bch(v_this, b, c, hu);
    const int tid = opaque_tid(), wid = tid >> 6, lane = tid & 63, fq = lane >> 4, fc = lane & 15;
    LAS float* Ls = (LAS float*)(lds + HgLds::LS); LAS float* Kr = (LAS float*)(lds + HgLds::KR); LAS float* Qr = (LAS float*)(lds + HgLds::QR);
    LAS bf16_t* Qt = (LAS bf16_t*)(lds + HgLds::QT); LAS bf16_t* Qh = (LAS bf16_t*)(lds + HgLds::QH); LAS bf16_t* Kt = (LAS bf16_t*)(lds + HgLds::KT); LAS bf16_t* KhT = (LAS bf16_t*)(lds + HgLds::KHT);
    LAS bf16_t* VT = (LAS bf16_t*)(lds + HgLds::VT); LAS bf16_t* Ps = (LAS bf16_t*)(lds + HgLds::PS); LAS float* Av = (LAS float*)(lds + HgLds::AV);
    LAS bf16_t* RawT = (LAS bf16_t*)(lds + HgLds::RAW);
    const float lbv = ((const float*)(p.ws + WS_LB))[layer * 256 + hu * 64 + lane];
    const int i0 = c == 0 ? 48 : 0;
    unsigned char* rec = rec_hgrn(p, b, c, hu);
    lds_barrier();
    RR.q.to_lds(RawT, tid);
    if (v_next >= 0) RR.load(p, v_next, tid);
    lds_barrier();
    if (wid < 4) { float acc = 0.f; float afr[16];
#pragma unroll
        for (int ii = 0; ii < 16; ++ii) { const int i = 16 * wid + ii; afr[ii] = bf2f(RawT[i * 192 + 64 + lane]); }
#pragma unroll
        for (int ii = 0; ii < 16; ++ii) { const int i = 16 * wid + ii; float kk;
            { float af = afr[ii]; af = fminf(fmaxf(af, -30.f), 30.f);
                const float e = __expf(-af), sg = __builtin_amdgcn_rcpf(1.0f + e); const float f = lbv + (1.0f - lbv) * sg; const bool ok = i >= i0; kk = ok ? (1.0f - lbv) * e * sg : 0.f; acc += ok ? __log2f(fmaxf(f, 1e-30f)) : 0.f; }
            Ls[i * 64 + lane] = acc; Kr[i * 64 + lane] = kk; } }
    else {
#pragma unroll
        for (int n_ = 0; n_ < 16; ++n_) { const int e = tid - 256 + 256 * n_; const int i = e >> 6, d = e & 63;
            const LAS bf16_t* pr = RawT + i * 192; float q = silu_f(bf2f(pr[d])) * 0.125f, v = bf2f(pr[128 + d]); if (i < i0) { q = 0.f; v = 0.f; }
            Qr[i * 64 + d] = q; VT[d * LDP + i] = f2bf(v); } }
    lds_barrier();
#pragma unroll 2
    for (int n_ = 0; n_ < 8; ++n_) { const int e = tid + 512 * n_; const int i = e >> 6, d = e & 63, I = i >> 4;
        const float T0 = Ls[15 * 64 + d], T1 = Ls[31 * 64 + d], T2 = Ls[47 * 64 + d], T3 = Ls[63 * 64 + d];
        const float Bi = I == 0 ? 0.f : I == 1 ? T0 : I == 2 ? T0 + T1 : T0 + T1 + T2; const float Li = Ls[i * 64 + d], Gi = Bi + Li, Gl = T0 + T1 + T2 + T3;
        const float q = Qr[i * 64 + d], k = Kr[i * 64 + d];
        Qt[i * LDP + d] = f2bf(q * fexp2(Li)); Qh[i * LDP + d] = f2bf(q * fexp2(Gi)); KhT[d * LDP + i] = f2bf(k * fexp2(Gl - Gi));
        float Bp = Bi;
        Kt[((I == 0 ? 0 : I == 1 ? 16 : I == 2 ? 48 : 96) + i) * LDP + d] = f2bf(k * fexp2(Bp - Gi));
        if (I <= 0) { Bp = T0; Kt[(16 + i) * LDP + d] = f2bf(k * fexp2(Bp - Gi)); }
        if (I <= 1) { Bp = T0 + T1; Kt[(48 + i) * LDP + d] = f2bf(k * fexp2(Bp - Gi)); }
        if (I <= 2) { Bp = T0 + T1 + T2; Kt[(96 + i) * LDP + d] = f2bf(k * fexp2(Bp - Gi)); }
        if (i == 0) Av[d] = fexp2(Gl); }
    lds_barrier();
#pragma unroll
    for (int tt = 0; tt < 2; ++tt) { const int t = wid * 2 + tt, I = t >> 2, J = t & 3; f32x4 acc = (f32x4){0.f, 0.f, 0.f, 0.f};
        if (J <= I) { const int kb = (I == 0 ? 0 : I == 1 ? 16 : I == 2 ? 48 : 96) + 16 * J;
#pragma unroll
            for (int s = 0; s < 2; ++s) acc = mfma16(frag_ld(Kt, LDP, kb + fc, 32 * s + 8 * fq), frag_ld(Qt, LDP, 16 * I + fc, 32 * s + 8 * fq), acc); }
        const int i = 16 * I + fc;
#pragma unroll
        for (int r = 0; r < 4; ++r) { const int j = 16 * J + 4 * fq + r; acc[r] = (j <= i) ? acc[r] : 0.f; }
        st_bf4(Ps + i * LDP + 16 * J + 4 * fq, acc); }
    lds_barrier();
    { const int w = wid & 3; bf16x8 bb[2];
#pragma unroll
        for (int s = 0; s < 2; ++s) bb[s] = frag_ld(VT, LDP, 16 * w + fc, 32 * s + 8 * fq);
        const LAS bf16_t* At = wid < 4 ? Ps : KhT; unsigned char* dst = rec + (wid < 4 ? HR_OI : HR_DS);
#pragma unroll
        for (int m = 0; m < 4; ++m) { f32x4 acc = (f32x4){0.f, 0.f, 0.f, 0.f};
#pragma unroll
            for (int s = 0; s < 2; ++s) acc = mfma16(frag_ld(At, LDP, 16 * m + fc, 32 * s + 8 * fq), bb[s], acc);
            st_acc_bf4(dst + ((size_t)(w * 4 + m) * 64 + lane) * 8, acc); }
        *(bf16x8*)(rec + HR_QF + ((size_t)wid * 64 + lane) * 16) = frag_ld_perm(Qh, LDP, 16 * (wid >> 1) + fc, 32 * (wid & 1), fq);
        if (tid < 64) { float* gv = (float*)(rec + HR_VEC); gv[64 + tid] = Av[tid]; } }
}

struct SsdLds { static constexpr int CS = 0, BS = CS + 64 * LDP2 * 2, BT = BS + 64 * LDP2 * 2, XS = BT + 128 * LDP * 2, VT = XS + 64 * LDP2 * 2  , VH = VT + 2 * 64 * LDP * 2, PS = VH + 2 * 64 * LDP * 2  ,
    DT = PS + 67 * 384 * 2  , GV = DT + 512, END = GV + 512; };
constexpr int SSD_NPIECE = 67 * 48;
struct SsRaw { u32x4 raw[7]; float psmv;
    __device__ __forceinline__ void load(const Params& p, int t, int tid) { const int b = t / (NCHUNK * 2), c = (t >> 1) % NCHUNK, gg = t & 1, t0 = 64 * c - 48;
        const bf16_t* projb = (const bf16_t*)(p.ws + WS_PROJ) + (size_t)(b * TP) * NBIG;
#pragma unroll
        for (int k = 0; k < 7; ++k) { const int id = min(tid + 512 * k, SSD_NPIECE - 1), row = id / 48, seg = id % 48, tt = t0 - 3 + row;
            const u32x4 v = *(const u32x4*)(projb + (size_t)max(tt, 0) * NBIG + PC_CXBC + (seg >> 4) * 256 + gg * 128 + (seg & 15) * 8);
            raw[k] = tt >= 0 ? v : (u32x4){0u, 0u, 0u, 0u}; }
        psmv = ((const float*)(p.ws + WS_PSM))[(size_t)(b * TP + max(t0 + (tid & 63), 0)) * NSM + 8 + gg * 2 + ((tid >> 6) & 1)]; }
};
__device__ void ssd_pre_unit(const Params& p, int layer, int t_this, int t_next, SsRaw& RR, LAS unsigned char* lds) {
    const int b = t_this / (NCHUNK * 2), c = (t_this >> 1) % NCHUNK, gg = t_this & 1;
    const int tid = opaque_tid(), wid = tid >> 6, lane = tid & 63, fq = lane >> 4, fc = lane & 15;
    LAS bf16_t* Cs = (LAS bf16_t*)(lds + SsdLds::CS); LAS bf16_t* Bs = (LAS bf16_t*)(lds + SsdLds::BS); LAS bf16_t* BT = (LAS bf16_t*)(lds + SsdLds::BT); LAS bf16_t* Xs = (LAS bf16_t*)(lds + SsdLds::XS);
    LAS bf16_t* VT = (LAS bf16_t*)(lds + SsdLds::VT); LAS bf16_t* VH = (LAS bf16_t*)(lds + SsdLds::VH); LAS bf16_t* Ps = (LAS bf16_t*)(lds + SsdLds::PS); LAS bf16_t* RawT = Ps;
    LAS float* DTv = (LAS float*)(lds + SsdLds::DT); LAS float* Gv = (LAS float*)(lds + SsdLds::GV);
    const bf16_t* projb = (const bf16_t*)(p.ws + WS_PROJ) + (size_t)(b * TP) * NBIG; const float* psmb = (const float*)(p.ws + WS_PSM) + (size_t)(b * TP) * NSM;
    const float* cw = p.ssd_conv_w + (size_t)layer * 4 * 768; const float* cb = p.ssd_conv_b + (size_t)layer * 768;
    constexpr float L2E = 1.4426950408889634f;
    const int hh = wid >> 2, ws = wid & 3;
    const int i0 = c == 0 ? 48 : 0, t0 = 64 * c - 48;
    unsigned char* rec = rec_ssd(p, b, c, gg);
    const float psmv = RR.psmv;
    float cwr[3][5];
#pragma unroll
    for (int n = 0; n < 3; ++n) { const int ch = (tid + 512 * n) % 384, chf = (ch >> 7) * 256 + gg * 128 + (ch & 127);
#pragma unroll
        for (int j = 0; j < 4; ++j) cwr[n][j] = cw[j * 768 + chf];
        cwr[n][4] = cb[chf]; }
    lds_barrier();
    if (wid < 2) { const int hd = gg * 2 + wid;
        float dt = softplus_f(psmv + p.ssd_dt_bias[layer * 4 + hd]); dt = lane >= i0 ? dt : 0.f;
        float G = -dt * __expf(p.ssd_a_log[layer * 4 + hd]) * L2E;
#pragma unroll
        for (int o = 1; o < 64; o <<= 1) { const float t = lane_up(G, o, lane); if (lane >= o) G += t; }
        DTv[wid * 64 + lane] = dt; Gv[wid * 64 + lane] = G; }
#pragma unroll
    for (int k = 0; k < 7; ++k) { const int id = tid + 512 * k; if (id < SSD_NPIECE) *(LAS u32x4*)(RawT + (id / 48) * 384 + (id % 48) * 8) = RR.raw[k]; }
    if (t_next >= 0) RR.load(p, t_next, tid);
    lds_barrier();
#pragma unroll
    for (int n = 0; n < 3; ++n) { const int e = tid + 512 * n, ch = e % 384, tr = e / 384, part = ch >> 7, j = ch & 127;
        const float w0 = cwr[n][0], w1 = cwr[n][1], w2 = cwr[n][2], w3 = cwr[n][3], bias = cwr[n][4];
#pragma unroll
        for (int hf = 0; hf < 2; ++hf) { const int ib = 16 * tr + 8 * hf; float a[8], rw[11];
#pragma unroll
            for (int ii = 0; ii < 11; ++ii) rw[ii] = bf2f(RawT[(ib + ii) * 384 + ch]);
#pragma unroll
            for (int ii = 0; ii < 8; ++ii) { a[ii] = silu_f(bias + w0 * rw[ii] + w1 * rw[ii + 1] + w2 * rw[ii + 2] + w3 * rw[ii + 3]); if (ib + ii < i0) a[ii] = 0.f; }
            if (part == 0) { const int h2 = j >> 6, d = j & 63; const float gl = Gv[h2 * 64 + 63]; float xh[8];
#pragma unroll
                for (int ii = 0; ii < 8; ++ii) { const int i = ib + ii; Xs[i * LDP2 + j] = f2bf(a[ii]); a[ii] *= DTv[h2 * 64 + i]; xh[ii] = a[ii] * fexp2(gl - Gv[h2 * 64 + i]); }
                *(LAS u32x4*)(VT + (h2 * 64 + d) * LDP + ib) = pack_bf8(a); *(LAS u32x4*)(VH + (h2 * 64 + d) * LDP + ib) = pack_bf8(xh); }
            else if (part == 1) {
#pragma unroll
                for (int ii = 0; ii < 8; ++ii) Bs[(ib + ii) * LDP2 + j] = f2bf(a[ii]);
                *(LAS u32x4*)(BT + j * LDP + ib) = pack_bf8(a); }
            else {
#pragma unroll
                for (int ii = 0; ii < 8; ++ii) Cs[(ib + ii) * LDP2 + j] = f2bf(a[ii]); } } }
    lds_barrier();
#pragma unroll
    for (int tt = 0; tt < 2; ++tt) { const int t = wid * 2 + tt, I = t >> 2, J = t & 3; f32x4 acc = (f32x4){0.f, 0.f, 0.f, 0.f};
        if (J <= I) {
#pragma unroll
            for (int s = 0; s < 4; ++s) acc = mfma16(frag_ld(Bs, LDP2, 16 * J + fc, 32 * s + 8 * fq), frag_ld(Cs, LDP2, 16 * I + fc, 32 * s + 8 * fq), acc); }
        const int i = 16 * I + fc;
#pragma unroll
        for (int h2 = 0; h2 < 2; ++h2) { f32x4 pv; const float gi = Gv[h2 * 64 + i];
#pragma unroll
            for (int r = 0; r < 4; ++r) { const int j = 16 * J + 4 * fq + r; pv[r] = (j <= i && j >= i0) ? acc[r] * fexp2(gi - Gv[h2 * 64 + j]) : 0.f; }
            st_bf4(Ps + (h2 * 64 + i) * LDP + 16 * J + 4 * fq, pv); } }
    lds_barrier();
    { bf16x8 bv[2], bh[2]; unsigned char* hrec = rec + SS_HEAD + (size_t)hh * 24576; const float dsk = p.ssd_d[layer * 4 + gg * 2 + hh];
#pragma unroll
        for (int s = 0; s < 2; ++s) { bv[s] = frag_ld(VT, LDP, hh * 64 + 16 * ws + fc, 32 * s + 8 * fq); bh[s] = frag_ld(VH, LDP, hh * 64 + 16 * ws + fc, 32 * s + 8 * fq); }
#pragma unroll
        for (int mi = 0; mi < 4; ++mi) { f32x4 o1 = (f32x4){0.f, 0.f, 0.f, 0.f};
#pragma unroll
            for (int s = 0; s < 2; ++s) o1 = mfma16(frag_ld(Ps, LDP, hh * 64 + 16 * mi + fc, 32 * s + 8 * fq), bv[s], o1);
#pragma unroll
            for (int r = 0; r < 4; ++r) o1[r] += dsk * bf2f(Xs[(16 * mi + 4 * fq + r) * LDP2 + hh * 64 + 16 * ws + fc]);
            st_acc_bf4(hrec + ((size_t)(ws * 4 + mi) * 64 + lane) * 8, o1); }
#pragma unroll
        for (int m = 0; m < 8; ++m) { f32x4 d = (f32x4){0.f, 0.f, 0.f, 0.f};
#pragma unroll
            for (int s = 0; s < 2; ++s) d = mfma16(frag_ld(BT, LDP, 16 * m + fc, 32 * s + 8 * fq), bh[s], d);
            st_acc_bf4(hrec + 8192 + ((size_t)(ws * 8 + m) * 64 + lane) * 8, d); }
#pragma unroll
        for (int x = 0; x < 2; ++x) { const int sl = wid * 2 + x; *(bf16x8*)(rec + SS_QF + ((size_t)sl * 64 + lane) * 16) = frag_ld_perm(Cs, LDP2, 16 * (sl >> 2) + fc, 32 * (sl & 3), fq); }
        if (tid < 128) { float* gv = (float*)(rec + SS_VEC + (size_t)(tid >> 6) * 512); gv[tid & 63] = fexp2(Gv[tid]); if ((tid & 63) == 0) gv[64] = fexp2(Gv[(tid >> 6) * 64 + 63]); } }
}

struct GdLds { static constexpr int QF = 0, KF = 16384, VF = 32768, QN = 49152, KN = QN + 64 * LDP * 2, KNT = KN + 64 * LDP * 2, NM = KNT + 64 * LDP * 2, QK = NM + 64 * LDP * 2, WT = QK + 64 * LDP * 2,
    MD = WT + 64 * LDP * 2  , TD = MD + 4096  , GV = TD + 2048, BV = GV + 256, RAW = BV + 256, END = RAW + 67 * 192 * 2; };
struct GdRaw { Raw192<67> q;
    __device__ __forceinline__ void load(const Params& p, int v, int tid) { int b, c, h; unit_bch(v, b, c, h); const int t0 = 64 * c - 48;
        q.load((const bf16_t*)(p.ws + WS_PROJ) + (size_t)(b * TP) * NBIG, t0 - 3, PC_BQKV + h * 64, PC_BQKV + 256 + h * 64, PC_BQKV + 512 + h * 64, tid);
        const float* ps = (const float*)(p.ws + WS_PSM) + (size_t)(b * TP + max(t0 + (tid & 63), 0)) * NSM; q.sv[0] = ps[h]; q.sv[1] = ps[4 + h]; }
};
__device__ void gdn_pre_unit(const Params& p, int layer, int v_this, int v_next, GdRaw& RR, LAS unsigned char* lds) {
    int b, c, hu; unit_bch(v_this, b, c, hu);
    const int tid = opaque_tid(), wid = tid >> 6, lane = tid & 63, fq = lane >> 4, fc = lane & 15;
    LAS float* Qf = (LAS float*)(lds + GdLds::QF); LAS float* Kf = (LAS float*)(lds + GdLds::KF); LAS float* Vf = (LAS float*)(lds + GdLds::VF);
    LAS bf16_t* Qn = (LAS bf16_t*)(lds + GdLds::QN); LAS bf16_t* Kn = (LAS bf16_t*)(lds + GdLds::KN); LAS bf16_t* KnT = (LAS bf16_t*)(lds + GdLds::KNT);
    LAS bf16_t* NM = (LAS bf16_t*)(lds + GdLds::NM); LAS bf16_t* QK = (LAS bf16_t*)(lds + GdLds::QK); LAS bf16_t* Wt = (LAS bf16_t*)(lds + GdLds::WT);
    LAS float* MD = (LAS float*)(lds + GdLds::MD); LAS bf16_t* TD = (LAS bf16_t*)(lds + GdLds::TD); LAS float* Gv = (LAS float*)(lds + GdLds::GV); LAS float* Bv = (LAS float*)(lds + GdLds::BV);
    LAS bf16_t* RawT = (LAS bf16_t*)(lds + GdLds::RAW);
    const float* cw = p.gdn_conv_w + (size_t)layer * 4 * 768;
    unsigned char* gd = rec_gdn(p, b, c, hu);
    constexpr float L2E = 1.4426950408889634f;
    const int i0 = c == 0 ? 48 : 0;
    const float sva = RR.q.sv[0], svb = RR.q.sv[1];
    float cwr[3][4];
#pragma unroll
    for (int n_ = 0; n_ < 3; ++n_) { const int ch = (tid + 512 * n_) % 192, chf = (ch >> 6) * 256 + hu * 64 + (ch & 63);
#pragma unroll
        for (int j = 0; j < 4; ++j) cwr[n_][j] = cw[j * 768 + chf]; }
    lds_barrier();
    RR.q.to_lds(RawT, tid);
    if (v_next >= 0) RR.load(p, v_next, tid);
    lds_barrier();
    if (wid == 0) {
        float g = -__expf(p.gdn_a_log[layer * 4 + hu]) * softplus_f(sva + p.gdn_dt_bias[layer * 4 + hu]) * L2E, be = sigmoid_f(svb); if (lane < i0) { g = 0.f; be = 0.f; }
#pragma unroll
        for (int o = 1; o < 64; o <<= 1) { const float t = lane_up(g, o, lane); if (lane >= o) g += t; }
        Gv[lane] = g; Bv[lane] = be; }
#pragma unroll
    for (int n_ = 0; n_ < 3; ++n_) { const int e = tid + 512 * n_; const int ch = e % 192, tr = e / 192, part = ch >> 6, d = ch & 63, chf = part * 256 + hu * 64 + d;
        const float w0 = cwr[n_][0], w1 = cwr[n_][1], w2 = cwr[n_][2], w3 = cwr[n_][3];
        float raw[11];
#pragma unroll
        for (int ii = 0; ii < 11; ++ii) raw[ii] = bf2f(RawT[(8 * tr + ii) * 192 + ch]);
        LAS float* dst = part == 0 ? Qf : part == 1 ? Kf : Vf;
#pragma unroll
        for (int ii = 0; ii < 8; ++ii) { const int i = 8 * tr + ii;
            float a = silu_f(w0 * raw[ii] + w1 * raw[ii + 1] + w2 * raw[ii + 2] + w3 * raw[ii + 3]); if (i < i0) a = 0.f;
            dst[i * 64 + d] = a; } }
    lds_barrier();
    { const int ri = tid >> 3, sg = tid & 7; float q[8], k[8], sq = 0.f, sk = 0.f;
#pragma unroll
        for (int x = 0; x < 8; ++x) { q[x] = Qf[ri * 64 + sg * 8 + x]; k[x] = Kf[ri * 64 + sg * 8 + x]; sq += q[x] * q[x]; sk += k[x] * k[x]; }
        sq = sum8(sq); sk = sum8(sk);
        const float rq = rsqrtf(sq + EPSF) * 0.125f, rk = rsqrtf(sk + EPSF);
#pragma unroll
        for (int x = 0; x < 8; ++x) { q[x] *= rq; k[x] *= rk; Kf[ri * 64 + sg * 8 + x] = k[x]; KnT[(sg * 8 + x) * LDP + ri] = f2bf(k[x]); }
        *(LAS u32x4*)(Qn + ri * LDP + sg * 8) = pack_bf8(q); *(LAS u32x4*)(Kn + ri * LDP + sg * 8) = pack_bf8(k); }
    lds_barrier();
#pragma unroll
    for (int tt = 0; tt < 2; ++tt) { const int t = wid * 2 + tt, I = t >> 2, J = t & 3; f32x4 a1 = (f32x4){0.f, 0.f, 0.f, 0.f}, a2 = (f32x4){0.f, 0.f, 0.f, 0.f};
        if (J <= I) {
#pragma unroll
            for (int s = 0; s < 2; ++s) { const bf16x8 kj = frag_ld(Kn, LDP, 16 * J + fc, 32 * s + 8 * fq); a1 = mfma16(kj, frag_ld(Kn, LDP, 16 * I + fc, 32 * s + 8 * fq), a1); a2 = mfma16(kj, frag_ld(Qn, LDP, 16 * I + fc, 32 * s + 8 * fq), a2); } }
        const int i = 16 * I + fc; const float gi = Gv[i], bi = Bv[i]; f32x4 nm, qk;
#pragma unroll
        for (int r = 0; r < 4; ++r) { const int j = 16 * J + 4 * fq + r; const float dec = j <= i ? fexp2(gi - Gv[j]) : 0.f; const float mm = j < i ? a1[r] * dec * bi : 0.f; nm[r] = -mm; qk[r] = a2[r] * dec;
            if (J == I) MD[(I * 16 + fc) * 16 + 4 * fq + r] = mm; }
        st_bf4(NM + i * LDP + 16 * J + 4 * fq, nm); st_bf4(QK + i * LDP + 16 * J + 4 * fq, qk); }
    lds_barrier();
    if (wid < 4) { const int I = wid, cc = lane & 15; float mrow[16], x[16];
#pragma unroll
        for (int i = 0; i < 16; ++i) mrow[i] = MD[(I * 16 + i) * 16 + cc];
#pragma unroll
        for (int i = 0; i < 16; ++i) x[i] = (i == cc) ? 1.0f : 0.0f;
#pragma unroll
        for (int j = 0; j < 16; ++j) {
#pragma unroll
            for (int i = j + 1; i < 16; ++i) x[i] -= __int_as_float(__builtin_amdgcn_readlane(__float_as_int(mrow[i]), j)) * x[j]; }
        if (lane < 16) {
#pragma unroll
            for (int i = 0; i < 16; ++i) TD[(I * 16 + i) * 16 + cc] = f2bf(x[i]); } }
    lds_barrier();
    const int isW = wid >> 2, ws = wid & 3, colx = 16 * ws + fc;
    const LAS float* rhs = isW ? Kf : Vf;
    f32x4 X[4];
    const f32x4 zero4 = (f32x4){0.f, 0.f, 0.f, 0.f};
#pragma unroll
    for (int I = 0; I < 4; ++I) { f32x4 acc;
#pragma unroll
        for (int r = 0; r < 4; ++r) { const int j = 16 * I + 4 * fq + r; const float sc = Bv[j] * (isW ? fexp2(Gv[j]) : 1.0f); acc[r] = sc * rhs[j * 64 + colx]; }
        if (I >= 1) acc = mfma16(frag_ld_perm(NM, LDP, 16 * I + fc, 0, fq), pack_acc2(X[0], I > 1 ? X[1] : zero4), acc);
        if (I == 3) acc = mfma16(frag_ld_perm(NM, LDP, 48 + fc, 32, fq), pack_acc2(X[2], zero4), acc);
        const bf16x4 tlo = *(const LAS bf16x4*)(TD + (I * 16 + fc) * 16 + 4 * fq); const bf16x4 z4 = (bf16x4){0, 0, 0, 0};
        X[I] = mfma16(__builtin_shufflevector(tlo, z4, 0, 1, 2, 3, 4, 5, 6, 7), pack_acc2(acc, zero4), zero4); }
    if (!isW) {
#pragma unroll
        for (int m = 0; m < 4; ++m) st_acc_bf4(gd + GD_U + ((size_t)(ws * 4 + m) * 64 + lane) * 8, X[m]); }
    else {
#pragma unroll
        for (int m = 0; m < 4; ++m)
#pragma unroll
            for (int r = 0; r < 4; ++r) Wt[(16 * m + 4 * fq + r) * LDP + colx] = f2bf(-X[m][r]); }
    lds_barrier();
    { const int tsel = wid >> 1; const LAS bf16_t* tile = tsel == 0 ? Wt : tsel == 1 ? Qn : tsel == 2 ? QK : KnT; unsigned char* dst = gd + (tsel == 0 ? GD_W : tsel == 1 ? GD_Q : tsel == 2 ? GD_P : GD_K);
#pragma unroll
        for (int x = 0; x < 4; ++x) { const int sl = (wid & 1) * 4 + x, m = sl >> 1, s = sl & 1; bf16x8 f = frag_ld_perm(tile, LDP, 16 * m + fc, 32 * s, fq);
            if (tsel == 1) { const float eg = fexp2(Gv[16 * m + fc]); const float sc[8] = {eg, eg, eg, eg, eg, eg, eg, eg}; f = frag_scale(f, sc); }
            if (tsel == 3) { float sc[8];
#pragma unroll
                for (int e = 0; e < 8; ++e) sc[e] = fexp2(Gv[63] - Gv[32 * s + 16 * (e >> 2) + 4 * fq + (e & 3)]);
                f = frag_scale(f, sc); }
            *(bf16x8*)(dst + ((size_t)sl * 64 + lane) * 16) = f; } }
    if (tid == 0) { float* gv = (float*)(gd + GD_VEC); gv[128] = fexp2(Gv[63]); }
}

template <int MIX> struct SeqRegs {
    static constexpr int DK = MIX == 2 ? 128 : 64, NT = DK / 16;
    u32x2 oi[4]; u32x2 ds[MIX == 1 ? 1 : NT]; f32x4 eg[MIX == 2 ? 4 : 1]; f32x4 al[MIX == 0 ? 4 : 1];
    __device__ __forceinline__ void load(const Params& p, int b, int c, int hd, int ws, int lane, int fq) {
        const unsigned char* base = MIX == 2 ? rec_ssd(p, b, c, hd >> 1) : MIX == 0 ? rec_hgrn(p, b, c, hd) : MIX == 1 ? rec_gdn(p, b, c, hd) : rec_ret(p, b, c, hd);
        const unsigned char* o = MIX == 2 ? base + SS_HEAD + (size_t)(hd & 1) * 24576 : MIX == 1 ? base + GD_U : base + HR_OI;
        const unsigned char* d = MIX == 2 ? o + 8192 : base + HR_DS; const float* gv = (const float*)(MIX == 2 ? base + SS_VEC + (size_t)(hd & 1) * 512 : MIX == 1 ? base + GD_VEC : base + HR_VEC);
#pragma unroll
        for (int mi = 0; mi < 4; ++mi) { oi[mi] = *(const u32x2*)(o + ((size_t)(ws * 4 + mi) * 64 + lane) * 8); if (MIX == 2) eg[mi] = *(const f32x4*)(gv + 16 * mi + 4 * fq); }
        if (MIX != 1) {
#pragma unroll
            for (int m = 0; m < NT; ++m) ds[m] = *(const u32x2*)(d + ((size_t)(ws * NT + m) * 64 + lane) * 8); }
#pragma unroll
        for (int m = 0; m < (MIX == 0 ? 4 : 1); ++m) al[m] = MIX == 0 ? *(const f32x4*)(gv + 64 + 16 * m + 4 * fq) : (f32x4){gv[MIX == 1 ? 128 : 64], 0.f, 0.f, 0.f};
    }
};
__device__ __forceinline__ f32x4 unpack_acc(const u32x2& w) { return (f32x4){__uint_as_float(w.x << 16), __uint_as_float(w.x & 0xffff0000u), __uint_as_float(w.y << 16), __uint_as_float(w.y & 0xffff0000u)}; }
template <int MIX>
__device__ void seq_item(const Params& p, int layer, int b_in, int hd_in, LAS unsigned char* lds) {
    constexpr int DK = MIX == 2 ? 128 : 64, NT = DK / 16, NS = DK / 32;
    constexpr int NFS = MIX == 2 ? 16 : MIX == 1 ? 32 : 8, FPW = NFS / 2;
    constexpr int YC = MIX == 0 ? 0 : MIX == 1 ? 256 : MIX == 2 ? 512 : 768;
    const int b = __builtin_amdgcn_readfirstlane(b_in), hd = __builtin_amdgcn_readfirstlane(hd_in);
    const int tid = opaque_tid(), wid = __builtin_amdgcn_readfirstlane(tid >> 6), lane = tid & 63, fq = lane >> 4, fc = lane & 15;
    const int ws = wid & 3; const bool cw = wid < 4, lw = wid == 4 || wid == 5, sw = wid >= 6;
    const int fs0 = (wid & 1) * FPW;
    LAS unsigned char* FS = lds;
    LAS float* Os = (LAS float*)(lds + 65536);
    bf16_t* yb = (bf16_t*)(p.ws + WS_Y) + (size_t)(b * TP) * DM + YC + hd * 64;
    auto store_rows = [&](int c) {
        const int i0 = c == 0 ? 48 : 0, t0 = 64 * c - 48, ri = (wid - 6) * 32 + (lane >> 1), hf = lane & 1; const LAS float* src = Os + (c & 1) * 64 * OSP + ri * OSP + hf * 32;
        float o[32];
#pragma unroll
        for (int k4 = 0; k4 < 8; ++k4) { const f32x4 v = *(const LAS f32x4*)(src + 4 * k4); o[4 * k4] = v[0]; o[4 * k4 + 1] = v[1]; o[4 * k4 + 2] = v[2]; o[4 * k4 + 3] = v[3]; }
        if (ri >= i0) { u32x4* dst = (u32x4*)(yb + (size_t)(t0 + ri) * DM + hf * 32);
#pragma unroll
            for (int k8 = 0; k8 < 4; ++k8) dst[k8] = pack_bf8(o + 8 * k8); } };
    auto fbase = [&](int c) -> const unsigned char* { return MIX == 2 ? rec_ssd(p, b, c, hd >> 1) + SS_QF : MIX == 1 ? rec_gdn(p, b, c, hd) + GD_W : (MIX == 0 ? rec_hgrn(p, b, c, hd) : rec_ret(p, b, c, hd)) + HR_QF; };
    f32x4 S[NT];
#pragma unroll
    for (int m = 0; m < NT; ++m) S[m] = (f32x4){0.f, 0.f, 0.f, 0.f};
    const f32x4 zero4 = (f32x4){0.f, 0.f, 0.f, 0.f};
    SeqRegs<MIX> R0, R1; bf16x8 fr[FPW], fr2[FPW];
    if (cw) { R0.load(p, b, 0, hd, ws, lane, fq); R1.load(p, b, 1, hd, ws, lane, fq); }
    else if (lw) { const unsigned char* f0 = fbase(0); const unsigned char* f1 = fbase(1); const unsigned char* f2 = fbase(2);
#pragma unroll
        for (int x = 0; x < FPW; ++x) fr2[x] = *(const bf16x8*)(f0 + ((size_t)(fs0 + x) * 64 + lane) * 16);
#pragma unroll
        for (int x = 0; x < FPW; ++x) fr[x] = *(const bf16x8*)(f1 + ((size_t)(fs0 + x) * 64 + lane) * 16);
#pragma unroll
        for (int x = 0; x < FPW; ++x) *(LAS bf16x8*)(FS + ((size_t)(fs0 + x) * 64 + lane) * 16) = fr2[x];
#pragma unroll
        for (int x = 0; x < FPW; ++x) fr2[x] = *(const bf16x8*)(f2 + ((size_t)(fs0 + x) * 64 + lane) * 16); }
    lds_barrier();
    if (cw) {
        auto step = [&](const int c, SeqRegs<MIX>& R) __attribute__((always_inline)) {
            LAS float* Ob = Os + (c & 1) * 64 * OSP + 16 * ws + fc;
            const LAS unsigned char* Fc = FS + (size_t)((c & 1) * NFS) * 1024 + lane * 16;

            bf16x8 Sb[NS];
#pragma unroll
            for (int s = 0; s < NS; ++s) Sb[s] = pack_acc2(S[2 * s], S[2 * s + 1]);
            if (MIX == 1) {
                bf16x8 ub[2]; f32x4 u[4];
#pragma unroll
                for (int m = 0; m < 4; ++m) { u[m] = unpack_acc(R.oi[m]);
#pragma unroll
                    for (int s = 0; s < 2; ++s) u[m] = mfma16(*(const LAS bf16x8*)(Fc + (m * 2 + s) * 1024), Sb[s], u[m]); }
#pragma unroll
                for (int s = 0; s < 2; ++s) ub[s] = pack_acc2(u[2 * s], u[2 * s + 1]);
#pragma unroll
                for (int mi = 0; mi < 4; ++mi) { f32x4 o = zero4;
#pragma unroll
                    for (int s = 0; s < 2; ++s) { o = mfma16(*(const LAS bf16x8*)(Fc + (16 + mi * 2 + s) * 1024), ub[s], o); o = mfma16(*(const LAS bf16x8*)(Fc + (8 + mi * 2 + s) * 1024), Sb[s], o); }
#pragma unroll
                    for (int r = 0; r < 4; ++r) Ob[(16 * mi + 4 * fq + r) * OSP] = o[r]; }
                const float al = R.al[0][0];
#pragma unroll
                for (int m = 0; m < 4; ++m) { S[m] = S[m] * al;
#pragma unroll
                    for (int s = 0; s < 2; ++s) S[m] = mfma16(*(const LAS bf16x8*)(Fc + (24 + m * 2 + s) * 1024), ub[s], S[m]); }
            } else {
#pragma unroll
                for (int mi = 0; mi < 4; ++mi) { f32x4 o2 = zero4;
#pragma unroll
                    for (int s = 0; s < NS; ++s) o2 = mfma16(*(const LAS bf16x8*)(Fc + (mi * NS + s) * 1024), Sb[s], o2);
                    const f32x4 o1 = unpack_acc(R.oi[mi]);
#pragma unroll
                    for (int r = 0; r < 4; ++r) Ob[(16 * mi + 4 * fq + r) * OSP] = o1[r] + (MIX == 2 ? R.eg[MIX == 2 ? mi : 0][r] : 1.0f) * o2[r]; }
#pragma unroll
                for (int m = 0; m < NT; ++m) { const f32x4 d = unpack_acc(R.ds[MIX == 1 ? 0 : m]);
#pragma unroll
                    for (int r = 0; r < 4; ++r) S[m][r] = (MIX == 0 ? R.al[MIX == 0 ? (m & 3) : 0][r] : R.al[0][0]) * S[m][r] + d[r]; }
            }
            R.load(p, b, min(c + 2, NCHUNK - 1), hd, ws, lane, fq);
            lds_barrier();
        };
        for (int c = 0; c < NCHUNK; c += 2) { step(c, R0); if (c + 1 < NCHUNK) step(c + 1, R1); }
    } else if (lw) {
        auto lstep = [&](const int c, bf16x8 (&f)[FPW]) __attribute__((always_inline)) {
            const unsigned char* f3 = fbase(min(c + 3, NCHUNK - 1));
#pragma unroll
            for (int x = 0; x < FPW; ++x) *(LAS bf16x8*)(FS + ((size_t)(((c + 1) & 1) * NFS + fs0 + x) * 64 + lane) * 16) = f[x];
#pragma unroll
            for (int x = 0; x < FPW; ++x) f[x] = *(const bf16x8*)(f3 + ((size_t)(fs0 + x) * 64 + lane) * 16);
            lds_barrier(); };
        for (int c = 0; c < NCHUNK; c += 2) { lstep(c, fr); if (c + 1 < NCHUNK) lstep(c + 1, fr2); }
    } else {
        for (int c = 0; c < NCHUNK; ++c) { if (c > 0) store_rows(c - 1); lds_barrier(); }
        store_rows(NCHUNK - 1);
    }
    if (cw) { float* so = p.out + (MIX == 0 ? O_HGRN_P : MIX == 1 ? O_GDN_P : MIX == 2 ? O_SSD_P : O_RET_P) + (((size_t)layer * NB + b) * 4 + hd) * (DK * 64);
#pragma unroll
        for (int m = 0; m < NT; ++m)
#pragma unroll
            for (int r = 0; r < 4; ++r) so[(16 * m + 4 * fq + r) * 64 + 16 * ws + fc] = S[m][r]; }
    if (MIX == 1 || (MIX == 2 && (hd & 1) == 0)) { const bf16_t* projb = (const bf16_t*)(p.ws + WS_PROJ) + (size_t)(b * TP) * NBIG;
        float* co = p.out + (MIX == 1 ? O_GCONV_P : O_SCONV_P) + ((size_t)layer * NB + b) * 3 * 768; constexpr int NC = MIX == 1 ? 192 : 384;
        for (int e = tid; e < 3 * NC; e += 512) { const int r = e / NC, ch = e % NC, chf = MIX == 1 ? (ch >> 6) * 256 + hd * 64 + (ch & 63) : (ch >> 7) * 256 + (hd >> 1) * 128 + (ch & 127);
            co[r * 768 + chf] = bf2f(projb[(size_t)(TP - 3 + r) * NBIG + (MIX == 1 ? PC_BQKV : PC_CXBC) + chf]); } }
}

__device__ void ph_post(const Params& p_in, int layer, int blk, int nblk) {
    Params p = p_in; asm volatile("" : "+s"(p.ws), "+s"(p.out));
    const int tid = opaque_tid(), wid = tid >> 6, lane = tid & 63;
    const bf16_t* proj = (const bf16_t*)(p.ws + WS_PROJ); bf16_t* y = (bf16_t*)(p.ws + WS_Y);
    for (int t = blk * 8 + wid; t < MP * 2; t += nblk * 8) { const int row = t >> 1, half = t & 1, ch = half * 512 + lane * 8;
        const int kind = half * 2 + (lane >> 5), cl = (lane & 31) * 8;
        const u32x4 ow = *(const u32x4*)(y + (size_t)row * DM + ch);
        const u32x4 zw = *(const u32x4*)(proj + (size_t)row * NBIG + (kind == 0 ? PC_AZ : kind == 1 ? PC_BZ : kind == 2 ? PC_CZ : PC_DZ) + cl);
        const float* nwp = (kind == 0 ? p.hgrn_norm_w : kind == 1 ? p.gdn_norm_w : kind == 2 ? p.ssd_norm_w : p.ret_norm_w) + layer * 256 + cl;
        const f32x4 w0 = *(const f32x4*)nwp, w1 = *(const f32x4*)(nwp + 4);
        float o[8], z[8]; unpack_bf8(ow, o); unpack_bf8(zw, z);
        const float nw[8] = {w0[0], w0[1], w0[2], w0[3], w1[0], w1[1], w1[2], w1[3]};
        if (kind == 2) {
            float q = 0.f;
#pragma unroll
            for (int k = 0; k < 8; ++k) { o[k] *= silu_f(z[k]); q += o[k] * o[k]; }
            q = sum16(q);
            const float rstd = rsqrtf(q * (1.0f / 128.0f) + EPSF);
#pragma unroll
            for (int k = 0; k < 8; ++k) o[k] *= rstd * nw[k];
        } else if (kind == 3) {
            const float* nbp = p.ret_norm_b + layer * 256 + cl; const f32x4 b0 = *(const f32x4*)nbp, b1 = *(const f32x4*)(nbp + 4); const float nb[8] = {b0[0], b0[1], b0[2], b0[3], b1[0], b1[1], b1[2], b1[3]};
            float s = 0.f;
#pragma unroll
            for (int k = 0; k < 8; ++k) s += o[k];
            s = sum8(s); const float mu = s * (1.0f / 64.0f); float q = 0.f;
#pragma unroll
            for (int k = 0; k < 8; ++k) { o[k] -= mu; q += o[k] * o[k]; }
            q = sum8(q); const float rstd = rsqrtf(q * (1.0f / 64.0f) + EPSF);
#pragma unroll
            for (int k = 0; k < 8; ++k) o[k] = (o[k] * rstd * nw[k] + nb[k]) * silu_f(z[k]);
        } else {
            float q = 0.f;
#pragma unroll
            for (int k = 0; k < 8; ++k) q += o[k] * o[k];
            q = sum8(q); const float rstd = rsqrtf(q * (1.0f / 64.0f) + EPSF);
#pragma unroll
            for (int k = 0; k < 8; ++k) o[k] = o[k] * rstd * nw[k] * silu_f(z[k]);
        }
        *(u32x4*)(y + (size_t)row * DM + ch) = pack_bf8(o);
    }
}

constexpr int N_MU = 14;
__device__ void ph_pre(const Params& p_in, int layer, LAS unsigned char* lds_in, int blk, int nblk) {
    Params p = p_in; asm volatile("" : "+s"(p.ws), "+s"(p.out));
    LAS unsigned char* lds = lds_in; asm volatile("" : "+s"(lds));
    const int tid = opaque_tid();
    convert_weights(p, layer + 1 < DEPTH ? layer + 1 : -1, layer, (LAS float*)lds, tid, blk, nblk);
    { GdRaw R; int v = blk; if (v < NB * NCHUNK * 4) R.load(p, v, tid);
        for (; v < NB * NCHUNK * 4; v += nblk) gdn_pre_unit(p, layer, v, v + nblk < NB * NCHUNK * 4 ? v + nblk : -1, R, lds); }
    { SsRaw R; int t = (blk + 224) % nblk; if (t < NB * NCHUNK * 2) R.load(p, t, tid);
        for (; t < NB * NCHUNK * 2; t += nblk) ssd_pre_unit(p, layer, t, t + nblk < NB * NCHUNK * 2 ? t + nblk : -1, R, lds); }
    { HgRaw R; int v = (blk + 192) % nblk; if (v < NB * NCHUNK * 4) R.load(p, v, tid);
        for (; v < NB * NCHUNK * 4; v += nblk) hgrn_pre_unit(p, layer, v, v + nblk < NB * NCHUNK * 4 ? v + nblk : -1, R, lds); }
    { RetRaw R; int v = (blk + 160) % nblk; if (v < NB * NCHUNK * 4) R.load(p, v, tid);
        for (; v < NB * NCHUNK * 4; v += nblk) ret_pre_unit(p, layer, v, v + nblk < NB * NCHUNK * 4 ? v + nblk : -1, R, lds); }
}
__device__ void ph_seq(const Params& p_in, int layer, LAS unsigned char* lds_in, int blk, int nblk) {
    Params p = p_in; asm volatile("" : "+s"(p.ws), "+s"(p.out));
    LAS unsigned char* lds = lds_in; asm volatile("" : "+s"(lds));
    LAS float* L = (LAS float*)lds;
    if (blk < 128) { const int b = blk >> 4, k = blk & 15;
#ifndef REP_SQ
#define REP_SQ 1
#endif
        for (int rep = 0; rep < REP_SQ; ++rep)
        if (k < 4) seq_item<2>(p, layer, b, k, lds); else if (k < 8) seq_item<1>(p, layer, b, k - 4, lds); else if (k < 12) seq_item<0>(p, layer, b, k - 8, lds); else seq_item<3>(p, layer, b, k - 12, lds); }
    else for (int d = blk - 128; d < DECB * N_MU; d += nblk - 128) { const int s = NB + d / N_MU, mu = d % N_MU;
#ifndef REP_DEC2
#define REP_DEC2 1
#endif
        for (int rep = 0; rep < REP_DEC2; ++rep)
        if (mu < 4) mixer_item<0>(p, layer, s, mu, L); else if (mu < 8) mixer_item<1>(p, layer, s, mu - 4, L); else if (mu < 10) mixer_item<2>(p, layer, s, mu - 8, L); else mixer_item<3>(p, layer, s, mu - 10, L); }
}

__device__ void ph_final(const Params& p_in, LAS unsigned char* lds_in, int blk, int nblk) {
    Params p = p_in; asm volatile("" : "+s"(p.ws), "+s"(p.out));
    LAS unsigned char* lds = lds_in; asm volatile("" : "+s"(lds));
    if (blk < 4) out_tail(p, DEPTH - 1, lds, blk);

    const int tid = opaque_tid(), wid = tid >> 6, lane = tid & 63;
    const float* h = (const float*)(p.ws + WS_H);
    for (int pass = 0; pass < 2; ++pass) {
    if (pass == 1) flag_wait((unsigned*)(p.ws + WS_BAR) + FLAG_WORD0 + 2 * (DEPTH - 1), 4u, (unsigned*)(p.ws + WS_BAR));
    const int r_lo = pass == 0 ? (blk >= 4 ? (blk - 4) * 8 + wid : MMAIN) : MMAIN + blk * 8 + wid, r_hi = pass == 0 ? MMAIN : MROWS, r_st = (pass == 0 ? nblk - 4 : nblk) * 8;
    for (int row = r_lo; row < r_hi; row += r_st) {
        float* dst;
        if (row < MP) { const int b = row / TP, t = row % TP; if (t < NMETA) continue; dst = p.out + O_YP + ((size_t)b * SEQ + (t - NMETA)) * DM; } else dst = p.out + O_YS + (size_t)(row - MP) * DM;
        f32x4 v[4]; float ss = 0.f;
#pragma unroll
        for (int j = 0; j < 4; ++j) { v[j] = *(const f32x4*)(h + (size_t)row * DM + j * 256 + lane * 4); ss += v[j][0] * v[j][0] + v[j][1] * v[j][1] + v[j][2] * v[j][2] + v[j][3] * v[j][3]; }
        const float r = rsqrtf(wave_sum(ss, lane) * (1.0f / DM) + EPSF);
#pragma unroll
        for (int j = 0; j < 4; ++j) { const f32x4 w = *(const f32x4*)(p.final_norm_w + j * 256 + lane * 4); *(f32x4*)(dst + j * 256 + lane * 4) = v[j] * r * w; }
    }
    }
}

constexpr int LDS_STAGE = 160 * 1024 - 256;
constexpr int LDS_BYTES = LDS_STAGE + 16;
static_assert(MixLds::END * 4 <= LDS_STAGE && RetLds::END <= LDS_STAGE && SsdLds::END <= LDS_STAGE && 2 * 64 * LDP * 2 <= SsdLds::DT - SsdLds::PS && HgLds::END <= LDS_STAGE && GdLds::END <= LDS_STAGE && pg8::STAGE_BYTES <= LDS_STAGE && 65536 + 2 * 64 * OSP * 4 <= LDS_STAGE, "LDS carve");

__global__ void __launch_bounds__(512, 2) k_mega(Params p) {
    extern __shared__ __attribute__((aligned(16))) unsigned char smem[];
    LAS unsigned char* lds = (LAS unsigned char*)smem;
    const int blk = blockIdx.x, nblk = gridDim.x;
    volatile LAS unsigned* xbw = (volatile LAS unsigned*)(lds + LDS_STAGE);
    if (threadIdx.x < 4) xbw[threadIdx.x] = 0u;
    __syncthreads();
    XcdBarrier xb = xcd_barrier_post((unsigned*)(p.ws + WS_BAR), xbw);
#ifndef REP_PREP
#define REP_PREP 1
#endif
#ifndef REP_ROWNORM
#define REP_ROWNORM 1
#endif
#ifndef REP_GEMMIN
#define REP_GEMMIN 1
#endif
#ifndef REP_GDNPRE
#define REP_GDNPRE 1
#endif
#ifndef REP_MIXER
#define REP_MIXER 1
#endif
    for (int r = 0; r < REP_PREP; ++r) { ph_prep(p, lds, blk, nblk); if (r + 1 < REP_PREP) xcd_barrier(xb); }
    cooperative_groups::this_grid().sync();
    xcd_barrier(xb);
#pragma unroll 1
    for (int l = 0; l < DEPTH; ++l) {
        for (int r = 0; r < REP_ROWNORM; ++r) { ph_rownorm(p, l, lds, blk, nblk); xcd_barrier(xb); }
        for (int r = 0; r < REP_GEMMIN; ++r) { ph_gemm_in(p, l, lds, blk, nblk); xcd_barrier(xb); }
#ifndef REP_A
#define REP_A 1
#define REP_B 1
#endif
        for (int r = 0; r < REP_A; ++r) { ph_pre(p, l, lds, blk, nblk); xcd_barrier(xb); }
        for (int r = 0; r < REP_B; ++r) { ph_seq(p, l, lds, blk, nblk); xcd_barrier(xb); }
        ph_post(p, l, blk, nblk); xcd_barrier(xb);
        ph_gemm_out(p, l, lds, blk, nblk);
        xcd_barrier(xb);
    }
    ph_final(p, lds, blk, nblk);
}

extern "C" void kernel_launch(void* const* d_in, const int* in_sizes, int n_in, void* d_out, int out_size, void* d_ws, size_t ws_size, hipStream_t stream) {
    static int grid = 0;
    if (grid == 0) {
        if (n_in != 27 || (size_t)out_size != O_END || ws_size < WS_END) { fprintf(stderr, "kernel_launch: unexpected shapes: n_in %d out %d (want %zu) ws %zu (want %zu)\n", n_in, out_size, (size_t)O_END, ws_size, (size_t)WS_END); grid = -1; return; }
        if (hipFuncSetAttribute((const void*)k_mega, hipFuncAttributeMaxDynamicSharedMemorySize, LDS_BYTES) != hipSuccess) { fprintf(stderr, "kernel_launch: hipFuncSetAttribute failed\n"); grid = -1; return; }
        int dev = 0, cus = 0, per_cu = 0;
        if (hipGetDevice(&dev) != hipSuccess || hipDeviceGetAttribute(&cus, hipDeviceAttributeMultiprocessorCount, dev) != hipSuccess) { fprintf(stderr, "kernel_launch: device query failed\n"); grid = -1; return; }
        if (hipOccupancyMaxActiveBlocksPerMultiprocessor(&per_cu, (const void*)k_mega, 512, LDS_BYTES) != hipSuccess || per_cu < 1) { fprintf(stderr, "kernel_launch: occupancy query says %d blocks per CU\n", per_cu); grid = -1; return; }
        grid = cus;
    }
    if (grid < 0) return;
    Params p{};
    const float** pp = (const float**)&p;
    for (int i = 0; i < 27; ++i) pp[i] = (const float*)d_in[i];
    p.out = (float*)d_out; p.ws = (unsigned char*)d_ws;
    (void)hipMemsetAsync((unsigned char*)d_ws + WS_BAR, 0, 16384, stream);
    void* args[] = {&p};
    const hipError_t e = hipLaunchCooperativeKernel((const void*)k_mega, dim3(grid), dim3(512), args, LDS_BYTES, stream);
    if (e != hipSuccess) fprintf(stderr, "kernel_launch: cooperative launch failed: %s (grid %d)\n", hipGetErrorString(e), grid);
}
```

Baseline: 2.311 ms.

## Overlap gemm_in tail with pre phase, move weight conversion, restructure HGRN and GDN prep

The input GEMM phase now covers only the main rows. The last 16 blocks compute the remaining row tiles inside the pre phase and publish a flag. Pre units that depend on those rows wait on the flag, and one extra GDN unit is redistributed per block. Next-layer W_in conversion moves into the post phase, and all phase functions are force-inlined, reading ws/out bases from LDS. HGRN prep is reorganised into per-wave 8-row segments with register-held cumulative sums, and GDN's Gl-Gi key scaling is folded into the transpose store. These changes aim to cut barrier idle time and redundant exp/LDS traffic, but add flag-wait coupling and code-size/register pressure.

```diff
diff --git a/kernel.hip b/kernel.hip
--- a/kernel.hip
+++ b/kernel.hip
@@ -59,6 +59,8 @@
     const float* ret_norm_w; const float* ret_norm_b; const float* w_out; const float* final_norm_w;
     float* out; unsigned char* ws;
 };
+__device__ __forceinline__ void phase_bases(Params& p);
+
 
 __device__ __forceinline__ float bf2f(bf16_t b) { return __uint_as_float(((unsigned)b) << 16); }
 __device__ __forceinline__ bf16_t f2bf(float f) { unsigned u = __float_as_uint(f); u += 0x7FFFu + ((u >> 16) & 1u); return (bf16_t)(u >> 16); }
@@ -67,6 +69,13 @@
 __device__ __forceinline__ float silu_f(float x) { return x * __builtin_amdgcn_rcpf(1.0f + __expf(-x)); }
 __device__ __forceinline__ float softplus_f(float x) { return x > 20.0f ? x : log1pf(__expf(x)); }
 __device__ __forceinline__ void lds_barrier() { asm volatile("s_waitcnt lgkmcnt(0)" ::: "memory"); __builtin_amdgcn_s_barrier(); asm volatile("" ::: "memory"); }
+__device__ __forceinline__ unsigned long long opaque_u64(unsigned long long v) { unsigned lo = (unsigned)v, hi = (unsigned)(v >> 32); asm volatile("" : "+v"(lo), "+v"(hi));
+    lo = __builtin_amdgcn_readfirstlane(lo); hi = __builtin_amdgcn_readfirstlane(hi); return ((unsigned long long)hi << 32) | lo; }
+__device__ __forceinline__ unsigned opaque_u32(unsigned v) { asm volatile("" : "+v"(v)); return __builtin_amdgcn_readfirstlane(v); }
+constexpr int LDS_BASES = 160 * 1024 - 256 + 32;
+__device__ __forceinline__ unsigned long long ld_base(int k) { const volatile LAS unsigned* q = (const volatile LAS unsigned*)(unsigned long)(LDS_BASES + 8 * k);
+    const unsigned lo = __builtin_amdgcn_readfirstlane(q[0]), hi = __builtin_amdgcn_readfirstlane(q[1]); return ((unsigned long long)hi << 32) | lo; }
+__device__ __forceinline__ void phase_bases(Params& p) { p.ws = (unsigned char*)ld_base(0); p.out = (float*)ld_base(1); }
 __device__ __forceinline__ int opaque_tid() { int t = threadIdx.x; asm volatile("" : "+v"(t)); return t; }
 __device__ __forceinline__ float lane_xor(float v, int k, int lane) { return __int_as_float(__builtin_amdgcn_ds_bpermute((lane ^ k) << 2, __float_as_int(v))); }
 __device__ __forceinline__ float lane_up(float v, int k, int lane) { return __int_as_float(__builtin_amdgcn_ds_bpermute(((lane - k) & 63) << 2, __float_as_int(v))); }
@@ -326,9 +335,9 @@
     __syncthreads();
 }
 
-__device__ void ph_prep(const Params& p_in, LAS unsigned char* lds_in, int blk, int nblk) {
-    Params p = p_in; asm volatile("" : "+s"(p.ws), "+s"(p.out));
-    LAS unsigned char* lds = lds_in; asm volatile("" : "+s"(lds));
+__device__ __forceinline__ void ph_prep(const Params& p_in, LAS unsigned char* lds_in, int blk, int nblk) {
+    Params p = p_in; p.ws = (unsigned char*)ld_base(0); p.out = (float*)ld_base(1);
+    LAS unsigned char* lds = (LAS unsigned char*)opaque_u32((unsigned)(unsigned long)lds_in);
 
     const int tid = opaque_tid();
     LAS float* tile = (LAS float*)lds;
@@ -362,9 +371,9 @@
     pg8::gemm_phase<pg8::EpiResid, pg8::OneUnit>(lds, g, S, E);
     flag_publish((unsigned*)(p.ws + WS_BAR) + FLAG_WORD0 + 2 * layer);
 }
-__device__ void ph_rownorm(const Params& p_in, int layer, LAS unsigned char* lds_in, int blk, int nblk) {
-    Params p = p_in; asm volatile("" : "+s"(p.ws), "+s"(p.out));
-    LAS unsigned char* lds = lds_in; asm volatile("" : "+s"(lds));
+__device__ __forceinline__ void ph_rownorm(const Params& p_in, int layer, LAS unsigned char* lds_in, int blk, int nblk) {
+    Params p = p_in; p.ws = (unsigned char*)ld_base(0); p.out = (float*)ld_base(1);
+    LAS unsigned char* lds = (LAS unsigned char*)opaque_u32((unsigned)(unsigned long)lds_in);
     const bool has_tail = layer > 0;
     if (has_tail && blk < 4) out_tail(p, layer - 1, lds, blk);
 
@@ -393,18 +402,18 @@
     }
 }
 
-__device__ void ph_gemm_in(const Params& p_in, int layer, LAS unsigned char* lds_in, int blk, int nblk) {
-    Params p = p_in; asm volatile("" : "+s"(p.ws), "+s"(p.out));
-    LAS unsigned char* lds = lds_in; asm volatile("" : "+s"(lds));
-
-    pg8::Gemm g{(const bf16_t*)(p.ws + WS_HB), (const bf16_t*)(p.ws + WS_WINT), MROWS, NBIG, DM};
-    pg8::StaticOrder S; S.init(MROWS, NBIG, nblk, blk);
+__device__ __forceinline__ void ph_gemm_in(const Params& p_in, int layer, LAS unsigned char* lds_in, int blk, int nblk) {
+    Params p = p_in; p.ws = (unsigned char*)ld_base(0); p.out = (float*)ld_base(1);
+    LAS unsigned char* lds = (LAS unsigned char*)opaque_u32((unsigned)(unsigned long)lds_in);
+
+    pg8::Gemm g{(const bf16_t*)(p.ws + WS_HB), (const bf16_t*)(p.ws + WS_WINT), MMAIN, NBIG, DM};
+    pg8::StaticOrder S; S.init(MMAIN, NBIG, nblk, blk);
     pg8::EpiProj E{(bf16_t*)(p.ws + WS_PROJ), NBIG, (const float*)(p.ws + WS_RS)};
     pg8::gemm_phase<pg8::EpiProj, pg8::StaticOrder>(lds, g, S, E);
 }
-__device__ void ph_gemm_out(const Params& p_in, int layer, LAS unsigned char* lds_in, int blk, int nblk) {
-    Params p = p_in; asm volatile("" : "+s"(p.ws), "+s"(p.out));
-    LAS unsigned char* lds = lds_in; asm volatile("" : "+s"(lds));
+__device__ __forceinline__ void ph_gemm_out(const Params& p_in, int layer, LAS unsigned char* lds_in, int blk, int nblk) {
+    Params p = p_in; p.ws = (unsigned char*)ld_base(0); p.out = (float*)ld_base(1);
+    LAS unsigned char* lds = (LAS unsigned char*)opaque_u32((unsigned)(unsigned long)lds_in);
 
     pg8::Gemm g{(const bf16_t*)(p.ws + WS_Y), (const bf16_t*)(p.ws + WS_WOUTT), MMAIN, DM, DM};
     pg8::StaticOrder S; S.init(MMAIN, DM, nblk, blk);
@@ -462,7 +471,7 @@
 }
 
 template <int MIX>
-__device__ void mixer_item(const Params& p, int layer, int s, int hu  , LAS float* L) {
+__device__ __forceinline__ void mixer_item(const Params& p, int layer, int s, int hu  , LAS float* L) {
     constexpr int DK = MIX == 2 ? 128 : 64, NV = MIX == 2 ? 16 : 8, KQ = 64 / NV, KR = DK / KQ, DVT = 8 * NV;
     const int tid = opaque_tid(), wid = tid >> 6, lane = tid & 63;
     const SeqInfo q = seq_info(s);
@@ -625,7 +634,7 @@
         for (int k = 0; k < 2; ++k) { const int id = tid + 512 * k, row = id >> 4, sg = id & 15; rt[k] = *(const u32x4*)((const float*)(p.ws + WS_ROT) + (size_t)max(t0 + row, 0) * 64 + sg * 4); } }
 };
 struct RetLds { static constexpr int QS = 0, KS = QS + 64 * LDP * 2, KT = KS + 64 * LDP * 2, VT = KT + 64 * LDP * 2, VH = VT + 64 * LDP * 2, PS = VH + 64 * LDP * 2, RAW = PS + 64 * LDP * 2, ROT = RAW + 64 * 192 * 2, END = ROT + 64 * 64 * 4; };
-__device__ void ret_pre_unit(const Params& p, int layer, int v_this, int v_next, RetRaw& RR, LAS unsigned char* lds) {
+__device__ __forceinline__ void ret_pre_unit(const Params& p, int layer, int v_this, int v_next, RetRaw& RR, LAS unsigned char* lds) {
     int b, c, hu; unit_bch(v_this, b, c, hu);
     const int tid = opaque_tid(), wid = tid >> 6, lane = tid & 63, fq = lane >> 4, fc = lane & 15;
     LAS bf16_t* Qs = (LAS bf16_t*)(lds + RetLds::QS); LAS bf16_t* Ks = (LAS bf16_t*)(lds + RetLds::KS); LAS bf16_t* KT = (LAS bf16_t*)(lds + RetLds::KT);
@@ -683,7 +692,7 @@
     __device__ __forceinline__ void load(const Params& p, int v, int tid) { int b, c, h; unit_bch(v, b, c, h);
         q.load((const bf16_t*)(p.ws + WS_PROJ) + (size_t)(b * TP) * NBIG, 64 * c - 48, PC_AQ + h * 64, PC_AF + h * 64, PC_AI + h * 64, tid); }
 };
-__device__ void hgrn_pre_unit(const Params& p, int layer, int v_this, int v_next, HgRaw& RR, LAS unsigned char* lds) {
+__device__ __forceinline__ void hgrn_pre_unit(const Params& p, int layer, int v_this, int v_next, HgRaw& RR, LAS unsigned char* lds) {
     int b, c, hu; unit_bch(v_this, b, c, hu);
     const int tid = opaque_tid(), wid = tid >> 6, lane = tid & 63, fq = lane >> 4, fc = lane & 15;
     LAS float* Ls = (LAS float*)(lds + HgLds::LS); LAS float* Kr = (LAS float*)(lds + HgLds::KR); LAS float* Qr = (LAS float*)(lds + HgLds::QR);
@@ -697,32 +706,37 @@
     RR.q.to_lds(RawT, tid);
     if (v_next >= 0) RR.load(p, v_next, tid);
     lds_barrier();
-    if (wid < 4) { float acc = 0.f; float afr[16];
-#pragma unroll
-        for (int ii = 0; ii < 16; ++ii) { const int i = 16 * wid + ii; afr[ii] = bf2f(RawT[i * 192 + 64 + lane]); }
-#pragma unroll
-        for (int ii = 0; ii < 16; ++ii) { const int i = 16 * wid + ii; float kk;
-            { float af = afr[ii]; af = fminf(fmaxf(af, -30.f), 30.f);
-                const float e = __expf(-af), sg = __builtin_amdgcn_rcpf(1.0f + e); const float f = lbv + (1.0f - lbv) * sg; const bool ok = i >= i0; kk = ok ? (1.0f - lbv) * e * sg : 0.f; acc += ok ? __log2f(fmaxf(f, 1e-30f)) : 0.f; }
-            Ls[i * 64 + lane] = acc; Kr[i * 64 + lane] = kk; } }
-    else {
-#pragma unroll
-        for (int n_ = 0; n_ < 16; ++n_) { const int e = tid - 256 + 256 * n_; const int i = e >> 6, d = e & 63;
-            const LAS bf16_t* pr = RawT + i * 192; float q = silu_f(bf2f(pr[d])) * 0.125f, v = bf2f(pr[128 + d]); if (i < i0) { q = 0.f; v = 0.f; }
-            Qr[i * 64 + d] = q; VT[d * LDP + i] = f2bf(v); } }
-    lds_barrier();
-#pragma unroll 2
-    for (int n_ = 0; n_ < 8; ++n_) { const int e = tid + 512 * n_; const int i = e >> 6, d = e & 63, I = i >> 4;
-        const float T0 = Ls[15 * 64 + d], T1 = Ls[31 * 64 + d], T2 = Ls[47 * 64 + d], T3 = Ls[63 * 64 + d];
-        const float Bi = I == 0 ? 0.f : I == 1 ? T0 : I == 2 ? T0 + T1 : T0 + T1 + T2; const float Li = Ls[i * 64 + d], Gi = Bi + Li, Gl = T0 + T1 + T2 + T3;
-        const float q = Qr[i * 64 + d], k = Kr[i * 64 + d];
-        Qt[i * LDP + d] = f2bf(q * fexp2(Li)); Qh[i * LDP + d] = f2bf(q * fexp2(Gi)); KhT[d * LDP + i] = f2bf(k * fexp2(Gl - Gi));
-        float Bp = Bi;
-        Kt[((I == 0 ? 0 : I == 1 ? 16 : I == 2 ? 48 : 96) + i) * LDP + d] = f2bf(k * fexp2(Bp - Gi));
-        if (I <= 0) { Bp = T0; Kt[(16 + i) * LDP + d] = f2bf(k * fexp2(Bp - Gi)); }
-        if (I <= 1) { Bp = T0 + T1; Kt[(48 + i) * LDP + d] = f2bf(k * fexp2(Bp - Gi)); }
-        if (I <= 2) { Bp = T0 + T1 + T2; Kt[(96 + i) * LDP + d] = f2bf(k * fexp2(Bp - Gi)); }
-        if (i == 0) Av[d] = fexp2(Gl); }
+    const int d = lane, ib = 8 * wid, I = wid >> 1;
+    float qv[8], kv[8], cl[8]; float run = 0.f;
+    {   float vv[8];
+#pragma unroll
+        for (int nn = 0; nn < 8; ++nn) { const int i = ib + nn; const LAS bf16_t* pr = RawT + i * 192; const bool ok = i >= i0;
+            float af = bf2f(pr[64 + d]); af = fminf(fmaxf(af, -30.f), 30.f);
+            const float e = __expf(-af), sg = __builtin_amdgcn_rcpf(1.0f + e), f = lbv + (1.0f - lbv) * sg;
+            kv[nn] = ok ? (1.0f - lbv) * e * sg : 0.f; run += ok ? __log2f(fmaxf(f, 1e-30f)) : 0.f; cl[nn] = run;
+            qv[nn] = ok ? silu_f(bf2f(pr[d])) * 0.125f : 0.f; vv[nn] = ok ? bf2f(pr[128 + d]) : 0.f; }
+        *(LAS u32x4*)(VT + d * LDP + ib) = pack_bf8(vv);
+        Ls[wid * 64 + d] = run; }
+    lds_barrier();
+    {   float bt[8];
+#pragma unroll
+        for (int w8 = 0; w8 < 8; ++w8) bt[w8] = Ls[w8 * 64 + d];
+        const float T0 = bt[0] + bt[1], T1 = bt[2] + bt[3], T2 = bt[4] + bt[5], T3 = bt[6] + bt[7], Gl = T0 + T1 + T2 + T3;
+        const float Bi = I == 0 ? 0.f : I == 1 ? T0 : I == 2 ? T0 + T1 : T0 + T1 + T2, half = (wid & 1) ? bt[wid - 1] : 0.f;
+        const float eB = fexp2(Bi), eGlB = fexp2(Gl - Bi), f1 = fexp2(T0 + (I >= 1 ? -T0 : 0.f) + 0.f);
+        const float B1 = T0, B2 = T0 + T1, B3 = T0 + T1 + T2; const float g1 = fexp2(B1 - Bi), g2 = fexp2(B2 - Bi), g3 = fexp2(B3 - Bi); (void)f1;
+        float qt[8], qh[8], kh[8], k0[8], k1[8], k2[8], k3[8];
+#pragma unroll
+        for (int nn = 0; nn < 8; ++nn) { const float L = fmaxf(cl[nn] + half, -120.f), eL = fexp2(L), eLi = __builtin_amdgcn_rcpf(eL), kk = kv[nn] * eLi;
+            qt[nn] = qv[nn] * eL; qh[nn] = qt[nn] * eB; kh[nn] = kk * eGlB; k0[nn] = kk; k1[nn] = kk * g1; k2[nn] = kk * g2; k3[nn] = kk * g3; }
+        *(LAS u32x4*)(KhT + d * LDP + ib) = pack_bf8(kh);
+#pragma unroll
+        for (int nn = 0; nn < 8; ++nn) { const int i = ib + nn; Qt[i * LDP + d] = f2bf(qt[nn]); Qh[i * LDP + d] = f2bf(qh[nn]);
+            if (I == 0) { Kt[(0 + i) * LDP + d] = f2bf(k0[nn]); Kt[(16 + i) * LDP + d] = f2bf(k1[nn]); Kt[(48 + i) * LDP + d] = f2bf(k2[nn]); Kt[(96 + i) * LDP + d] = f2bf(k3[nn]); }
+            else if (I == 1) { Kt[(16 + i) * LDP + d] = f2bf(k0[nn]); Kt[(48 + i) * LDP + d] = f2bf(k2[nn]); Kt[(96 + i) * LDP + d] = f2bf(k3[nn]); }
+            else if (I == 2) { Kt[(48 + i) * LDP + d] = f2bf(k0[nn]); Kt[(96 + i) * LDP + d] = f2bf(k3[nn]); }
+            else Kt[(96 + i) * LDP + d] = f2bf(k0[nn]); }
+        if (wid == 0) Av[d] = fexp2(Gl); }
     lds_barrier();
 #pragma unroll
     for (int tt = 0; tt < 2; ++tt) { const int t = wid * 2 + tt, I = t >> 2, J = t & 3; f32x4 acc = (f32x4){0.f, 0.f, 0.f, 0.f};
@@ -759,7 +773,7 @@
             raw[k] = tt >= 0 ? v : (u32x4){0u, 0u, 0u, 0u}; }
         psmv = ((const float*)(p.ws + WS_PSM))[(size_t)(b * TP + max(t0 + (tid & 63), 0)) * NSM + 8 + gg * 2 + ((tid >> 6) & 1)]; }
 };
-__device__ void ssd_pre_unit(const Params& p, int layer, int t_this, int t_next, SsRaw& RR, LAS unsigned char* lds) {
+__device__ __forceinline__ void ssd_pre_unit(const Params& p, int layer, int t_this, int t_next, SsRaw& RR, LAS unsigned char* lds) {
     const int b = t_this / (NCHUNK * 2), c = (t_this >> 1) % NCHUNK, gg = t_this & 1;
     const int tid = opaque_tid(), wid = tid >> 6, lane = tid & 63, fq = lane >> 4, fc = lane & 15;
     LAS bf16_t* Cs = (LAS bf16_t*)(lds + SsdLds::CS); LAS bf16_t* Bs = (LAS bf16_t*)(lds + SsdLds::BS); LAS bf16_t* BT = (LAS bf16_t*)(lds + SsdLds::BT); LAS bf16_t* Xs = (LAS bf16_t*)(lds + SsdLds::XS);
@@ -849,7 +863,7 @@
         q.load((const bf16_t*)(p.ws + WS_PROJ) + (size_t)(b * TP) * NBIG, t0 - 3, PC_BQKV + h * 64, PC_BQKV + 256 + h * 64, PC_BQKV + 512 + h * 64, tid);
         const float* ps = (const float*)(p.ws + WS_PSM) + (size_t)(b * TP + max(t0 + (tid & 63), 0)) * NSM; q.sv[0] = ps[h]; q.sv[1] = ps[4 + h]; }
 };
-__device__ void gdn_pre_unit(const Params& p, int layer, int v_this, int v_next, GdRaw& RR, LAS unsigned char* lds) {
+__device__ __forceinline__ void gdn_pre_unit(const Params& p, int layer, int v_this, int v_next, GdRaw& RR, LAS unsigned char* lds) {
     int b, c, hu; unit_bch(v_this, b, c, hu);
     const int tid = opaque_tid(), wid = tid >> 6, lane = tid & 63, fq = lane >> 4, fc = lane & 15;
     LAS float* Qf = (LAS float*)(lds + GdLds::QF); LAS float* Kf = (LAS float*)(lds + GdLds::KF); LAS float* Vf = (LAS float*)(lds + GdLds::VF);
@@ -892,9 +906,10 @@
 #pragma unroll
         for (int x = 0; x < 8; ++x) { q[x] = Qf[ri * 64 + sg * 8 + x]; k[x] = Kf[ri * 64 + sg * 8 + x]; sq += q[x] * q[x]; sk += k[x] * k[x]; }
         sq = sum8(sq); sk = sum8(sk);
-        const float rq = rsqrtf(sq + EPSF) * 0.125f, rk = rsqrtf(sk + EPSF);
-#pragma unroll
-        for (int x = 0; x < 8; ++x) { q[x] *= rq; k[x] *= rk; Kf[ri * 64 + sg * 8 + x] = k[x]; KnT[(sg * 8 + x) * LDP + ri] = f2bf(k[x]); }
+        const float rq = rsqrtf(sq + EPSF) * 0.125f, rk = rsqrtf(sk + EPSF), egl = fexp2(Gv[63] - Gv[ri]);
+#pragma unroll
+        for (int x = 0; x < 8; ++x) { q[x] *= rq; k[x] *= rk; KnT[(sg * 8 + x) * LDP + ri] = f2bf(k[x] * egl); }
+        *(LAS f32x4*)(Kf + ri * 64 + sg * 8) = (f32x4){k[0], k[1], k[2], k[3]}; *(LAS f32x4*)(Kf + ri * 64 + sg * 8 + 4) = (f32x4){k[4], k[5], k[6], k[7]};
         *(LAS u32x4*)(Qn + ri * LDP + sg * 8) = pack_bf8(q); *(LAS u32x4*)(Kn + ri * LDP + sg * 8) = pack_bf8(k); }
     lds_barrier();
 #pragma unroll
@@ -946,10 +961,6 @@
 #pragma unroll
         for (int x = 0; x < 4; ++x) { const int sl = (wid & 1) * 4 + x, m = sl >> 1, s = sl & 1; bf16x8 f = frag_ld_perm(tile, LDP, 16 * m + fc, 32 * s, fq);
             if (tsel == 1) { const float eg = fexp2(Gv[16 * m + fc]); const float sc[8] = {eg, eg, eg, eg, eg, eg, eg, eg}; f = frag_scale(f, sc); }
-            if (tsel == 3) { float sc[8];
-#pragma unroll
-                for (int e = 0; e < 8; ++e) sc[e] = fexp2(Gv[63] - Gv[32 * s + 16 * (e >> 2) + 4 * fq + (e & 3)]);
-                f = frag_scale(f, sc); }
             *(bf16x8*)(dst + ((size_t)sl * 64 + lane) * 16) = f; } }
     if (tid == 0) { float* gv = (float*)(gd + GD_VEC); gv[128] = fexp2(Gv[63]); }
 }
@@ -972,7 +983,7 @@
 };
 __device__ __forceinline__ f32x4 unpack_acc(const u32x2& w) { return (f32x4){__uint_as_float(w.x << 16), __uint_as_float(w.x & 0xffff0000u), __uint_as_float(w.y << 16), __uint_as_float(w.y & 0xffff0000u)}; }
 template <int MIX>
-__device__ void seq_item(const Params& p, int layer, int b_in, int hd_in, LAS unsigned char* lds) {
+__device__ __forceinline__ void seq_item(const Params& p, int layer, int b_in, int hd_in, LAS unsigned char* lds) {
     constexpr int DK = MIX == 2 ? 128 : 64, NT = DK / 16, NS = DK / 32;
     constexpr int NFS = MIX == 2 ? 16 : MIX == 1 ? 32 : 8, FPW = NFS / 2;
     constexpr int YC = MIX == 0 ? 0 : MIX == 1 ? 256 : MIX == 2 ? 512 : 768;
@@ -1076,9 +1087,11 @@
             co[r * 768 + chf] = bf2f(projb[(size_t)(TP - 3 + r) * NBIG + (MIX == 1 ? PC_BQKV : PC_CXBC) + chf]); } }
 }
 
-__device__ void ph_post(const Params& p_in, int layer, int blk, int nblk) {
-    Params p = p_in; asm volatile("" : "+s"(p.ws), "+s"(p.out));
+__device__ __forceinline__ void ph_post(const Params& p_in, int layer, LAS unsigned char* lds_in, int blk, int nblk) {
+    Params p = p_in; p.ws = (unsigned char*)ld_base(0); p.out = (float*)ld_base(1);
+    LAS unsigned char* lds = (LAS unsigned char*)opaque_u32((unsigned)(unsigned long)lds_in);
     const int tid = opaque_tid(), wid = tid >> 6, lane = tid & 63;
+    convert_weights(p, layer + 1 < DEPTH ? layer + 1 : -1, -1, (LAS float*)lds, tid, blk, nblk);
     const bf16_t* proj = (const bf16_t*)(p.ws + WS_PROJ); bf16_t* y = (bf16_t*)(p.ws + WS_Y);
     for (int t = blk * 8 + wid; t < MP * 2; t += nblk * 8) { const int row = t >> 1, half = t & 1, ch = half * 512 + lane * 8;
         const int kind = half * 2 + (lane >> 5), cl = (lane & 31) * 8;
@@ -1120,23 +1133,39 @@
 }
 
 constexpr int N_MU = 14;
-__device__ void ph_pre(const Params& p_in, int layer, LAS unsigned char* lds_in, int blk, int nblk) {
-    Params p = p_in; asm volatile("" : "+s"(p.ws), "+s"(p.out));
-    LAS unsigned char* lds = lds_in; asm volatile("" : "+s"(lds));
+__device__ __forceinline__ void ph_pre(const Params& p_in, int layer, LAS unsigned char* lds_in, int blk, int nblk) {
+    Params p = p_in; p.ws = (unsigned char*)ld_base(0); p.out = (float*)ld_base(1);
+    LAS unsigned char* lds = (LAS unsigned char*)opaque_u32((unsigned)(unsigned long)lds_in);
     const int tid = opaque_tid();
-    convert_weights(p, layer + 1 < DEPTH ? layer + 1 : -1, layer, (LAS float*)lds, tid, blk, nblk);
-    { GdRaw R; int v = blk; if (v < NB * NCHUNK * 4) R.load(p, v, tid);
-        for (; v < NB * NCHUNK * 4; v += nblk) gdn_pre_unit(p, layer, v, v + nblk < NB * NCHUNK * 4 ? v + nblk : -1, R, lds); }
-    { SsRaw R; int t = (blk + 224) % nblk; if (t < NB * NCHUNK * 2) R.load(p, t, tid);
-        for (; t < NB * NCHUNK * 2; t += nblk) ssd_pre_unit(p, layer, t, t + nblk < NB * NCHUNK * 2 ? t + nblk : -1, R, lds); }
-    { HgRaw R; int v = (blk + 192) % nblk; if (v < NB * NCHUNK * 4) R.load(p, v, tid);
-        for (; v < NB * NCHUNK * 4; v += nblk) hgrn_pre_unit(p, layer, v, v + nblk < NB * NCHUNK * 4 ? v + nblk : -1, R, lds); }
-    { RetRaw R; int v = (blk + 160) % nblk; if (v < NB * NCHUNK * 4) R.load(p, v, tid);
-        for (; v < NB * NCHUNK * 4; v += nblk) ret_pre_unit(p, layer, v, v + nblk < NB * NCHUNK * 4 ? v + nblk : -1, R, lds); }
-}
-__device__ void ph_seq(const Params& p_in, int layer, LAS unsigned char* lds_in, int blk, int nblk) {
-    Params p = p_in; asm volatile("" : "+s"(p.ws), "+s"(p.out));
-    LAS unsigned char* lds = lds_in; asm volatile("" : "+s"(lds));
+    constexpr int NU4 = NB * NCHUNK * 4, NU2 = NB * NCHUNK * 2, DEP4 = (7 * NCHUNK + 31) * 4, DEP2 = (7 * NCHUNK + 31) * 2;
+    unsigned* flag = (unsigned*)(p.ws + WS_BAR) + FLAG_WORD0 + 2 * layer + 1; unsigned* bar = (unsigned*)(p.ws + WS_BAR);
+    const bool tb = blk >= nblk - 16;
+    if (tb) {
+        pg8::Gemm g{(const bf16_t*)(p.ws + WS_HB), (const bf16_t*)(p.ws + WS_WINT), MROWS, NBIG, DM};
+        pg8::OneUnit S{MMAIN / 256, blk - (nblk - 16)};
+        pg8::EpiProj E{(bf16_t*)(p.ws + WS_PROJ), NBIG, (const float*)(p.ws + WS_RS)};
+        pg8::gemm_phase<pg8::EpiProj, pg8::OneUnit>(lds, g, S, E);
+        flag_publish(flag);
+    }
+    convert_weights(p, -1, layer, (LAS float*)lds, tid, blk, nblk);
+    { GdRaw R; int v = blk; if (v < NU4 && v < DEP4) R.load(p, v, tid);
+        for (; v < NU4; v += nblk) { if (tb && v >= nblk) break;
+            if (v >= DEP4) { flag_wait(flag, 16u, bar); R.load(p, v, tid); }
+            const int vn = v + nblk; gdn_pre_unit(p, layer, v, (vn < NU4 && vn < DEP4 && !(tb && vn >= nblk)) ? vn : -1, R, lds); }
+        if (blk >= 128 && blk < 176) { const int j = blk - 128, v2 = (nblk - 16) + (j & 15) + nblk * (1 + (j >> 4)); R.load(p, v2, tid); gdn_pre_unit(p, layer, v2, -1, R, lds); } }
+    { SsRaw R; int t = (blk + 224) % nblk; if (t < NU2 && t < DEP2) R.load(p, t, tid);
+        for (; t < NU2; t += nblk) { if (t >= DEP2) { flag_wait(flag, 16u, bar); R.load(p, t, tid); }
+            const int tn = t + nblk; ssd_pre_unit(p, layer, t, (tn < NU2 && tn < DEP2) ? tn : -1, R, lds); } }
+    { HgRaw R; int v = (blk + 192) % nblk; if (v < NU4 && v < DEP4) R.load(p, v, tid);
+        for (; v < NU4; v += nblk) { if (v >= DEP4) { flag_wait(flag, 16u, bar); R.load(p, v, tid); }
+            const int vn = v + nblk; hgrn_pre_unit(p, layer, v, (vn < NU4 && vn < DEP4) ? vn : -1, R, lds); } }
+    { RetRaw R; int v = (blk + 160) % nblk; if (v < NU4 && v < DEP4) R.load(p, v, tid);
+        for (; v < NU4; v += nblk) { if (v >= DEP4) { flag_wait(flag, 16u, bar); R.load(p, v, tid); }
+            const int vn = v + nblk; ret_pre_unit(p, layer, v, (vn < NU4 && vn < DEP4) ? vn : -1, R, lds); } }
+}
+__device__ __forceinline__ void ph_seq(const Params& p_in, int layer, LAS unsigned char* lds_in, int blk, int nblk) {
+    Params p = p_in; p.ws = (unsigned char*)ld_base(0); p.out = (float*)ld_base(1);
+    LAS unsigned char* lds = (LAS unsigned char*)opaque_u32((unsigned)(unsigned long)lds_in);
     LAS float* L = (LAS float*)lds;
     if (blk < 128) { const int b = blk >> 4, k = blk & 15;
 #ifndef REP_SQ
@@ -1152,9 +1181,9 @@
         if (mu < 4) mixer_item<0>(p, layer, s, mu, L); else if (mu < 8) mixer_item<1>(p, layer, s, mu - 4, L); else if (mu < 10) mixer_item<2>(p, layer, s, mu - 8, L); else mixer_item<3>(p, layer, s, mu - 10, L); }
 }
 
-__device__ void ph_final(const Params& p_in, LAS unsigned char* lds_in, int blk, int nblk) {
-    Params p = p_in; asm volatile("" : "+s"(p.ws), "+s"(p.out));
-    LAS unsigned char* lds = lds_in; asm volatile("" : "+s"(lds));
+__device__ __forceinline__ void ph_final(const Params& p_in, LAS unsigned char* lds_in, int blk, int nblk) {
+    Params p = p_in; p.ws = (unsigned char*)ld_base(0); p.out = (float*)ld_base(1);
+    LAS unsigned char* lds = (LAS unsigned char*)opaque_u32((unsigned)(unsigned long)lds_in);
     if (blk < 4) out_tail(p, DEPTH - 1, lds, blk);
 
     const int tid = opaque_tid(), wid = tid >> 6, lane = tid & 63;
@@ -1176,7 +1205,7 @@
 }
 
 constexpr int LDS_STAGE = 160 * 1024 - 256;
-constexpr int LDS_BYTES = LDS_STAGE + 16;
+constexpr int LDS_BYTES = LDS_STAGE + 64;
 static_assert(MixLds::END * 4 <= LDS_STAGE && RetLds::END <= LDS_STAGE && SsdLds::END <= LDS_STAGE && 2 * 64 * LDP * 2 <= SsdLds::DT - SsdLds::PS && HgLds::END <= LDS_STAGE && GdLds::END <= LDS_STAGE && pg8::STAGE_BYTES <= LDS_STAGE && 65536 + 2 * 64 * OSP * 4 <= LDS_STAGE, "LDS carve");
 
 __global__ void __launch_bounds__(512, 2) k_mega(Params p) {
@@ -1185,6 +1214,8 @@
     const int blk = blockIdx.x, nblk = gridDim.x;
     volatile LAS unsigned* xbw = (volatile LAS unsigned*)(lds + LDS_STAGE);
     if (threadIdx.x < 4) xbw[threadIdx.x] = 0u;
+    if (threadIdx.x == 0) { volatile LAS unsigned* q = (volatile LAS unsigned*)(unsigned long)LDS_BASES; const unsigned long long a = (unsigned long long)p.ws, b = (unsigned long long)p.out;
+        q[0] = (unsigned)a; q[1] = (unsigned)(a >> 32); q[2] = (unsigned)b; q[3] = (unsigned)(b >> 32); }
     __syncthreads();
     XcdBarrier xb = xcd_barrier_post((unsigned*)(p.ws + WS_BAR), xbw);
 #ifndef REP_PREP
@@ -1215,7 +1246,7 @@
 #endif
         for (int r = 0; r < REP_A; ++r) { ph_pre(p, l, lds, blk, nblk); xcd_barrier(xb); }
         for (int r = 0; r < REP_B; ++r) { ph_seq(p, l, lds, blk, nblk); xcd_barrier(xb); }
-        ph_post(p, l, blk, nblk); xcd_barrier(xb);
+        ph_post(p, l, lds, blk, nblk); xcd_barrier(xb);
         ph_gemm_out(p, l, lds, blk, nblk);
         xcd_barrier(xb);
     }
```

Result: faster. 2.217 ms (-4.1%).
